# Kernel optimization log

Measured on AMD Instinct MI355X. Metric: run time of the kernel, lower is better.

The kernel has to match this reference:

```python
"""Hybrid parallel-head-group decoder trunk (4 layers).

Each layer: x += 0.5 * SwiGLU(RMSNorm(x));  x += W_out [pool | conformer-conv | sgu | ssd](RMSNorm(x) @ W_in);
x += 0.5 * SwiGLU(RMSNorm(x)); final RMSNorm.  All token mixers are causal.
Input x: (BATCH, SEQ, D_MODEL) float32.  Output: (BATCH, SEQ, D_MODEL).
"""
import jax, jax.numpy as jnp
from jax import lax
import numpy as np

D_MODEL = 2048
BATCH = 2
SEQ = 8192
DEPTH = 4

D_MIX = D_MODEL
W_POOL = D_MIX // 4
W_CONV = D_MIX // 4
W_SGU = D_MIX // 4
W_SSM = D_MIX - W_POOL - W_CONV - W_SGU
POOL_WINDOWS = (2, 4, 8, 16)
POOL_GROUP = W_POOL // len(POOL_WINDOWS)
CONV_WIDTH = 31
SGU_CHUNK = 128
SGU_HEADS = 4
SGU_HEAD_DIM = W_SGU // SGU_HEADS
SSM_HEAD_DIM = 64
SSM_HEADS = W_SSM // SSM_HEAD_DIM
SSM_GROUPS = 2
SSM_STATE = 128
SSM_CONV = 4
SSM_CHUNK = 128
SSM_CONV_DIM = W_SSM + 2 * SSM_GROUPS * SSM_STATE
D_FF = ((8 * D_MODEL // 3 + 255) // 256) * 256
IN_SIZES = (W_POOL, W_CONV, W_CONV, W_SGU, W_SGU, W_SSM, SSM_CONV_DIM, SSM_HEADS)
IN_COLS = sum(IN_SIZES)
EPS = 1e-6


def rmsnorm(x, g):
    xf = x.astype(jnp.float32)
    y = xf * lax.rsqrt(jnp.mean(xf * xf, axis=-1, keepdims=True) + EPS)
    return (y * g.astype(jnp.float32)).astype(x.dtype)


def layernorm(x, g, b):
    xf = x.astype(jnp.float32)
    mu = jnp.mean(xf, axis=-1, keepdims=True)
    var = jnp.mean(jnp.square(xf - mu), axis=-1, keepdims=True)
    y = (xf - mu) * lax.rsqrt(var + EPS)
    return (y * g.astype(jnp.float32) + b.astype(jnp.float32)).astype(x.dtype)


def swiglu(h, w_gate, w_up, w_down):
    return (jax.nn.silu(h @ w_gate) * (h @ w_up)) @ w_down


def causal_depthwise_conv(x, w, b):
    k, c = w.shape
    y = lax.conv_general_dilated(
        x, w[:, None, :].astype(x.dtype), window_strides=(1,), padding=[(k - 1, 0)],
        dimension_numbers=("NWC", "WIO", "NWC"), feature_group_count=c)
    return y + b


def pool_mixer(a, w, scale):
    bsz, s, _ = a.shape
    af = a.astype(jnp.float32).reshape(bsz, s, len(POOL_WINDOWS), POOL_GROUP)
    cs = jnp.cumsum(af, axis=1)
    outs = []
    for g, win in enumerate(POOL_WINDOWS):
        c = cs[:, :, g]
        shifted = jnp.pad(c, ((0, 0), (win, 0), (0, 0)))[:, :s]
        count = jnp.minimum(jnp.arange(1, s + 1), win).astype(jnp.float32)[None, :, None]
        outs.append((c - shifted) / count - af[:, :, g])
    p = jnp.stack(outs, axis=2).astype(a.dtype)
    y = jnp.einsum("bsgc,gcd->bsgd", p, w).reshape(bsz, s, W_POOL)
    return y * scale


def conv_module(val, gate, dw_w, dw_b, ln_g, ln_b, pw_w, pw_b):
    h = val * jax.nn.sigmoid(gate)
    h = causal_depthwise_conv(h, dw_w, dw_b)
    h = jax.nn.silu(layernorm(h, ln_g, ln_b))
    return h @ pw_w + pw_b


def sgu_mixer(u, v, ln_g, ln_b, w_s, b_s):
    bsz, s, _ = u.shape
    u = jax.nn.gelu(u)
    v = layernorm(jax.nn.gelu(v), ln_g, ln_b)
    nc = s // SGU_CHUNK
    vc = v.reshape(bsz, nc, SGU_CHUNK, SGU_HEADS, SGU_HEAD_DIM)
    mask = jnp.tril(jnp.ones((SGU_CHUNK, SGU_CHUNK), dtype=bool))
    ws = jnp.where(mask, w_s, jnp.zeros_like(w_s))
    g = jnp.einsum("hts,bcshd->bcthd", ws, vc) + b_s.T[None, None, :, :, None]
    return u * g.reshape(bsz, s, W_SGU)


def ssd_mixer(z, xbc, dt_raw, conv_w, conv_b, dt_bias, a_log, d_skip, norm_g):
    bsz, s, _ = z.shape
    H, P, N, Q = SSM_HEADS, SSM_HEAD_DIM, SSM_STATE, SSM_CHUNK
    rep = SSM_HEADS // SSM_GROUPS
    xbc = jax.nn.silu(causal_depthwise_conv(xbc, conv_w, conv_b))
    xs, bm, cm = jnp.split(xbc, [W_SSM, W_SSM + SSM_GROUPS * N], axis=-1)
    xs = xs.astype(jnp.float32).reshape(bsz, s, H, P)
    bm = jnp.repeat(bm.astype(jnp.float32).reshape(bsz, s, SSM_GROUPS, N), rep, axis=2)
    cm = jnp.repeat(cm.astype(jnp.float32).reshape(bsz, s, SSM_GROUPS, N), rep, axis=2)
    dt = jax.nn.softplus(dt_raw.astype(jnp.float32) + dt_bias.astype(jnp.float32))
    a = -jnp.exp(a_log.astype(jnp.float32))
    nc = s // Q
    x_c = (xs * dt[..., None]).reshape(bsz, nc, Q, H, P)
    b_c = bm.reshape(bsz, nc, Q, H, N)
    c_c = cm.reshape(bsz, nc, Q, H, N)
    a_cs = jnp.cumsum((dt * a).reshape(bsz, nc, Q, H).transpose(0, 3, 1, 2), axis=-1)
    mask = jnp.tril(jnp.ones((Q, Q), dtype=bool))
    seg = a_cs[..., :, None] - a_cs[..., None, :]
    decay = jnp.where(mask, jnp.exp(jnp.where(mask, seg, 0.0)), 0.0)
    scores = jnp.einsum("bclhn,bcshn->bhcls", c_c, b_c) * decay
    y_diag = jnp.einsum("bhcls,bcshp->bclhp", scores, x_c)
    decay_states = jnp.exp(a_cs[..., -1:] - a_cs)
    states = jnp.einsum("bclhn,bhcl,bclhp->bchpn", b_c, decay_states, x_c)
    chunk_decay = jnp.exp(a_cs[..., -1])

    def step(hstate, inp):
        s_c, dec_c = inp
        return hstate * dec_c[..., None, None] + s_c, hstate

    h0 = jnp.zeros((bsz, H, P, N), jnp.float32)
    _, prev = lax.scan(step, h0, (states.transpose(1, 0, 2, 3, 4), chunk_decay.transpose(2, 0, 1)))
    prev = prev.transpose(1, 0, 2, 3, 4)
    y_off = jnp.einsum("bclhn,bchpn,bhcl->bclhp", c_c, prev, jnp.exp(a_cs))
    y = (y_diag + y_off).reshape(bsz, s, H, P) + xs * d_skip.astype(jnp.float32)[:, None]
    y = y.reshape(bsz, s, W_SSM) * jax.nn.silu(z.astype(jnp.float32))
    yg = y.reshape(bsz, s, SSM_GROUPS, W_SSM // SSM_GROUPS)
    yg = yg * lax.rsqrt(jnp.mean(yg * yg, axis=-1, keepdims=True) + EPS)
    return (yg.reshape(bsz, s, W_SSM) * norm_g.astype(jnp.float32)).astype(z.dtype)


def setup_inputs(seed: int = 0) -> dict:
    key = jax.random.key(seed)
    ks = iter(jax.random.split(key, 40))
    f32 = jnp.float32

    def dense(shape, fan_in):
        return jax.random.normal(next(ks), shape, f32) * (fan_in ** -0.5)

    def gain(shape):
        return 1.0 + 0.02 * jax.random.normal(next(ks), shape, f32)

    def bias(shape):
        return 0.02 * jax.random.normal(next(ks), shape, f32)

    L = DEPTH
    x = jax.random.normal(next(ks), (BATCH, SEQ, D_MODEL), f32)
    ffn1_norm = gain((L, D_MODEL))
    ffn1_w_gate = dense((L, D_MODEL, D_FF), D_MODEL)
    ffn1_w_up = dense((L, D_MODEL, D_FF), D_MODEL)
    ffn1_w_down = dense((L, D_FF, D_MODEL), D_FF)
    mix_norm = gain((L, D_MODEL))
    w_in = dense((L, D_MODEL, IN_COLS), D_MODEL)
    pool_w = dense((L, len(POOL_WINDOWS), POOL_GROUP, POOL_GROUP), POOL_GROUP)
    pool_scale = 1.0 + 0.1 * jax.random.normal(next(ks), (L, W_POOL), f32)
    conv_dw_w = dense((L, CONV_WIDTH, W_CONV), CONV_WIDTH)
    conv_dw_b = bias((L, W_CONV))
    conv_ln_g = gain((L, W_CONV))
    conv_ln_b = bias((L, W_CONV))
    conv_pw_w = dense((L, W_CONV, W_CONV), W_CONV)
    conv_pw_b = bias((L, W_CONV))
    sgu_ln_g = gain((L, W_SGU))
    sgu_ln_b = bias((L, W_SGU))
    sgu_w_s = dense((L, SGU_HEADS, SGU_CHUNK, SGU_CHUNK), SGU_CHUNK)
    sgu_b = gain((L, SGU_HEADS, SGU_CHUNK))
    ssm_conv_w = dense((L, SSM_CONV, SSM_CONV_DIM), SSM_CONV)
    ssm_conv_b = bias((L, SSM_CONV_DIM))
    u = jax.random.uniform(next(ks), (L, SSM_HEADS), f32)
    dt0 = jnp.maximum(jnp.exp(u * (jnp.log(0.1) - jnp.log(0.001)) + jnp.log(0.001)), 1e-4)
    ssm_dt_bias = dt0 + jnp.log(-jnp.expm1(-dt0))
    ssm_a_log = jnp.log(jax.random.uniform(next(ks), (L, SSM_HEADS), f32, 1.0, 16.0))
    ssm_d = gain((L, SSM_HEADS))
    ssm_norm = gain((L, W_SSM))
    w_out = dense((L, D_MIX, D_MODEL), D_MIX)
    ffn2_norm = gain((L, D_MODEL))
    ffn2_w_gate = dense((L, D_MODEL, D_FF), D_MODEL)
    ffn2_w_up = dense((L, D_MODEL, D_FF), D_MODEL)
    ffn2_w_down = dense((L, D_FF, D_MODEL), D_FF)
    final_norm = gain((D_MODEL,))
    return {
        "x": x,
        "ffn1_norm": ffn1_norm, "ffn1_w_gate": ffn1_w_gate, "ffn1_w_up": ffn1_w_up, "ffn1_w_down": ffn1_w_down,
        "mix_norm": mix_norm, "w_in": w_in,
        "pool_w": pool_w, "pool_scale": pool_scale,
        "conv_dw_w": conv_dw_w, "conv_dw_b": conv_dw_b, "conv_ln_g": conv_ln_g, "conv_ln_b": conv_ln_b,
        "conv_pw_w": conv_pw_w, "conv_pw_b": conv_pw_b,
        "sgu_ln_g": sgu_ln_g, "sgu_ln_b": sgu_ln_b, "sgu_w_s": sgu_w_s, "sgu_b": sgu_b,
        "ssm_conv_w": ssm_conv_w, "ssm_conv_b": ssm_conv_b, "ssm_dt_bias": ssm_dt_bias,
        "ssm_a_log": ssm_a_log, "ssm_d": ssm_d, "ssm_norm": ssm_norm,
        "w_out": w_out,
        "ffn2_norm": ffn2_norm, "ffn2_w_gate": ffn2_w_gate, "ffn2_w_up": ffn2_w_up, "ffn2_w_down": ffn2_w_down,
        "final_norm": final_norm,
    }


def reference(x, ffn1_norm, ffn1_w_gate, ffn1_w_up, ffn1_w_down, mix_norm, w_in,
              pool_w, pool_scale, conv_dw_w, conv_dw_b, conv_ln_g, conv_ln_b, conv_pw_w, conv_pw_b,
              sgu_ln_g, sgu_ln_b, sgu_w_s, sgu_b, ssm_conv_w, ssm_conv_b, ssm_dt_bias, ssm_a_log,
              ssm_d, ssm_norm, w_out, ffn2_norm, ffn2_w_gate, ffn2_w_up, ffn2_w_down, final_norm):
    split_points = list(np.cumsum(IN_SIZES)[:-1])
    for l in range(DEPTH):
        h = rmsnorm(x, ffn1_norm[l])
        x = x + 0.5 * swiglu(h, ffn1_w_gate[l], ffn1_w_up[l], ffn1_w_down[l])
        h = rmsnorm(x, mix_norm[l])
        proj = h @ w_in[l]
        a, c_val, c_gate, s_u, s_v, m_z, m_xbc, m_dt = jnp.split(proj, split_points, axis=-1)
        y_a = pool_mixer(a, pool_w[l], pool_scale[l])
        y_b = conv_module(c_val, c_gate, conv_dw_w[l], conv_dw_b[l], conv_ln_g[l], conv_ln_b[l],
                          conv_pw_w[l], conv_pw_b[l])
        y_c = sgu_mixer(s_u, s_v, sgu_ln_g[l], sgu_ln_b[l], sgu_w_s[l], sgu_b[l])
        y_d = ssd_mixer(m_z, m_xbc, m_dt, ssm_conv_w[l], ssm_conv_b[l], ssm_dt_bias[l],
                        ssm_a_log[l], ssm_d[l], ssm_norm[l])
        y = jnp.concatenate([y_a, y_b.astype(y_a.dtype), y_c.astype(y_a.dtype), y_d.astype(y_a.dtype)], axis=-1)
        x = x + y @ w_out[l]
        h = rmsnorm(x, ffn2_norm[l])
        x = x + 0.5 * swiglu(h, ffn2_w_gate[l], ffn2_w_up[l], ffn2_w_down[l])
    return rmsnorm(x, final_norm)
```

## Files before the change

### kernel.hip

```cpp
#include <hip/hip_runtime.h>
#include <cstdio>
#include <cstdint>
namespace pg8 {
#define PG8_LAS __attribute__((address_space(3)))
typedef unsigned short bf16_t;
typedef short bf16x8 __attribute__((ext_vector_type(8)));
typedef float f32x4 __attribute__((ext_vector_type(4)));
typedef unsigned u32x4 __attribute__((ext_vector_type(4)));
constexpr int BM = 256, BK = 64, HALF = 128, HTB = HALF * BK * 2  , STAGE_BYTES = 8 * HTB, NXCD = 8, WGM = 8;

__host__ __device__ __forceinline__ int lds_byte(int r, int c) { const int st = (r >> 4) * 2 + (c >> 5), rr = r & 15, cc = c & 31, ob = rr * 64 + cc * 2; return st * 1024 + (ob ^ (((ob >> 9) & 1) << 5)); }
__host__ __device__ __forceinline__ void stage_rc(int b, int& R, int& C) { const int st = b / 1024, sb = b % 1024, swz = sb ^ (((sb >> 9) & 1) << 5); R = (st >> 1) * 16 + swz / 64; C = (st & 1) * 32 + (swz % 64) / 2; }
__host__ __device__ __forceinline__ int perm32(int rho) { const int n = rho >> 4, i = rho & 15; return 8 * (i >> 2) + 4 * n + (i & 3); }

struct Unit { int pm, pn; };
struct Gemm { const bf16_t* A; const bf16_t* Bt; int M, N, K; };

struct StaticOrder {
    int nM, nN, nwg, G, c, wgm;
    __host__ __device__ void init(int M, int N, int G_, int c_, int wgm_ = WGM) { nM = M / BM; nN = N / BM; nwg = nM * nN; G = G_; c = c_; wgm = wgm_; }
    __host__ __device__ bool next(int i, Unit& u) const {
        const long L = (long)i * G + c; if (L >= nwg) return false;
        int wgid = (int)L; { const int q = nwg / NXCD, r = nwg % NXCD, xcd = wgid % NXCD, off = wgid / NXCD; wgid = (xcd < r ? xcd * (q + 1) : r * (q + 1) + (xcd - r) * q) + off; }
        const int nig = wgm * nN, gid = wgid / nig, fm = gid * wgm, gsz = (nM - fm) < wgm ? (nM - fm) : wgm;
        u.pm = fm + ((wgid % nig) % gsz); u.pn = (wgid % nig) / gsz; return true;
    }
    __device__ __forceinline__ void a_ready(const Unit&) const {}
    __device__ __forceinline__ void done(const Unit&) const {}
};
__device__ __forceinline__ unsigned cvt_pk_bf16(float lo, float hi) { unsigned r; asm volatile("v_cvt_pk_bf16_f32 %0, %1, %2" : "=v"(r) : "v"(lo), "v"(hi)); return r; }
typedef float f32x2 __attribute__((ext_vector_type(2)));
typedef __bf16 bf16x2v __attribute__((ext_vector_type(2)));
__device__ __forceinline__ unsigned pkbf(f32x2 v) { return __builtin_bit_cast(unsigned, __builtin_convertvector(v, bf16x2v)); }
struct RowScale {
    const unsigned long long* SS; const PG8_LAS float* rt; int pm0;
    __device__ __forceinline__ void load(float (&rs)[2][4], const Unit& u, int wr, int fr) const {
        if (u.pm == pm0) {
#pragma unroll
            for (int ai = 0; ai < 2; ++ai)
#pragma unroll
                for (int m = 0; m < 4; ++m) rs[ai][m] = rt[wr * 64 + fr + ai * HALF + m * 16];
        } else {
            const int row0 = u.pm * BM + wr * 64 + fr;
#pragma unroll
            for (int ai = 0; ai < 2; ++ai)
#pragma unroll
                for (int m = 0; m < 4; ++m) rs[ai][m] = __builtin_amdgcn_rsqf((float)SS[row0 + ai * HALF + m * 16] * (1.0f / (2048.0f * 1048576.0f)) + 1e-6f);
        }
    }
};
struct EpiSwiGLU {
    static constexpr bool PERM = true, AFTER_DRAIN = false;
    bf16_t* O; int ldc; RowScale R;
    __device__ __forceinline__ void operator()(const f32x4 (&acc)[2][2][4][2], const Unit& u, int wr, int wc, int fr, int fq) const {
        const int row0 = u.pm * BM + wr * 64 + fr, col0 = u.pn * HALF + wc * 32 + 8 * fq;
        float rs[2][4]; R.load(rs, u, wr, fr);
#pragma unroll
        for (int ai = 0; ai < 2; ++ai)
#pragma unroll
            for (int m = 0; m < 4; ++m) { bf16_t* rowp = O + (size_t)(row0 + ai * HALF + m * 16) * ldc + col0;
                const float r = rs[ai][m], rr = r * r, rn = r * -1.44269504089f;
                unsigned wv[4];
#pragma unroll
                for (int n = 0; n < 2; ++n)
#pragma unroll
                    for (int jp = 0; jp < 2; ++jp) { const f32x2 a = {acc[ai][0][m][n][2 * jp], acc[ai][0][m][n][2 * jp + 1]}, b = {acc[ai][1][m][n][2 * jp], acc[ai][1][m][n][2 * jp + 1]};
                        const f32x2 t = a * b, ar = a * rn;
                        f32x2 e = {__builtin_amdgcn_exp2f(ar.x), __builtin_amdgcn_exp2f(ar.y)};
                        e = e + 1.0f;
                        const f32x2 sg = {__builtin_amdgcn_rcpf(e.x), __builtin_amdgcn_rcpf(e.y)};
                        wv[2 * n + jp] = pkbf((t * rr) * sg); }
                u32x4 w; w.x = wv[0]; w.y = wv[1]; w.z = wv[2]; w.w = wv[3];
                *(u32x4*)rowp = w; }
    }
};
struct EpiBf16Rs {
    static constexpr bool PERM = true, AFTER_DRAIN = false;
    bf16_t* O; int ldc; RowScale R;
    __device__ __forceinline__ void operator()(const f32x4 (&acc)[2][2][4][2], const Unit& u, int wr, int wc, int fr, int fq) const {
        const int row0 = u.pm * BM + wr * 64 + fr, col0 = u.pn * BM + wc * 32 + 8 * fq;
        float rs[2][4]; R.load(rs, u, wr, fr);
        const int mode = (u.pn == 4 || u.pn == 5) ? 1 : (u.pn >= 6 && u.pn <= 9) ? 3 : (u.pn == 10 || u.pn == 11) ? 2 : 0;
        const float ca = mode == 3 ? 1.5957691216f : 1.0f, cb = mode == 3 ? 0.0713548163f : 0.0f;
#pragma unroll
        for (int ai = 0; ai < 2; ++ai)
#pragma unroll
            for (int m = 0; m < 4; ++m) { bf16_t* rowp = O + (size_t)(row0 + ai * HALF + m * 16) * ldc + col0; const float r = rs[ai][m];
#pragma unroll
                for (int bj = 0; bj < 2; ++bj) { unsigned wv[4];
#pragma unroll
                    for (int n = 0; n < 2; ++n)
#pragma unroll
                        for (int jp = 0; jp < 2; ++jp) { f32x2 x = {acc[ai][bj][m][n][2 * jp], acc[ai][bj][m][n][2 * jp + 1]}; x = x * r;
                            if (mode != 0) { const f32x2 y = x * ((x * x) * cb + ca) * -1.44269504089f;
                                f32x2 e = {__builtin_amdgcn_exp2f(y.x), __builtin_amdgcn_exp2f(y.y)}; e = e + 1.0f;
                                const f32x2 sg = {__builtin_amdgcn_rcpf(e.x), __builtin_amdgcn_rcpf(e.y)};
                                x = mode == 1 ? sg : x * sg; }
                            wv[2 * n + jp] = pkbf(x); }
                    u32x4 w; w.x = wv[0]; w.y = wv[1]; w.z = wv[2]; w.w = wv[3];
                    *(u32x4*)(rowp + bj * HALF) = w; } }
    }
};
struct EpiResAdd {
    static constexpr bool PERM = true, AFTER_DRAIN = false;
    bf16_t* XB; int ldc; float s; unsigned long long* SS;
    __device__ __forceinline__ void operator()(const f32x4 (&acc)[2][2][4][2], const Unit& u, int wr, int wc, int fr, int fq) const {
        const int row0 = u.pm * BM + wr * 64 + fr, col0 = u.pn * BM + wc * 32 + 8 * fq;
        u32x4 o[2][4][2];
#pragma unroll
        for (int ai = 0; ai < 2; ++ai)
#pragma unroll
            for (int m = 0; m < 4; ++m)
#pragma unroll
                for (int bj = 0; bj < 2; ++bj) o[ai][m][bj] = *(const u32x4*)(XB + (size_t)(row0 + ai * HALF + m * 16) * ldc + col0 + bj * HALF);
#pragma unroll
        for (int ai = 0; ai < 2; ++ai)
#pragma unroll
            for (int m = 0; m < 4; ++m) { bf16_t* rowp = XB + (size_t)(row0 + ai * HALF + m * 16) * ldc + col0; float sq = 0.f;
#pragma unroll
                for (int bj = 0; bj < 2; ++bj) { const u32x4 ow = o[ai][m][bj]; const f32x4 a0 = acc[ai][bj][m][0] * s, a1 = acc[ai][bj][m][1] * s;
                    u32x4 w;
                    w.x = cvt_pk_bf16(__uint_as_float(ow.x << 16) + a0[0], __uint_as_float(ow.x & 0xffff0000u) + a0[1]); w.y = cvt_pk_bf16(__uint_as_float(ow.y << 16) + a0[2], __uint_as_float(ow.y & 0xffff0000u) + a0[3]);
                    w.z = cvt_pk_bf16(__uint_as_float(ow.z << 16) + a1[0], __uint_as_float(ow.z & 0xffff0000u) + a1[1]); w.w = cvt_pk_bf16(__uint_as_float(ow.w << 16) + a1[2], __uint_as_float(ow.w & 0xffff0000u) + a1[3]);
                    *(u32x4*)(rowp + bj * HALF) = w;
                    if (SS) {
#pragma unroll
                        for (int e = 0; e < 4; ++e) { const float lo = __uint_as_float(w[e] << 16), hi = __uint_as_float(w[e] & 0xffff0000u); sq += lo * lo + hi * hi; } } }
                if (SS) { sq += __shfl_xor(sq, 16); sq += __shfl_xor(sq, 32);
                    if (fq == 0) __hip_atomic_fetch_add(SS + row0 + ai * HALF + m * 16, (unsigned long long)(sq * 1048576.0f + 0.5f), __ATOMIC_RELAXED, __HIP_MEMORY_SCOPE_AGENT); } }
    }
};

template <class Epi, class Sched, bool ALIGN_EPI = false, bool SP2 = false>
__device__ __forceinline__ void gemm_phase(PG8_LAS unsigned char* lds_in, const Gemm g, const Sched& S, const Epi& E, const int wave0) {
    PG8_LAS unsigned char* lds = lds_in; asm volatile("" : "+s"(lds));
    int wid_ = wave0; asm volatile("" : "+s"(wid_));
    unsigned msk_ = ~0u; asm volatile("" : "+s"(msk_));
    const int lane = (int)__builtin_amdgcn_mbcnt_hi(msk_, __builtin_amdgcn_mbcnt_lo(msk_, 0u)), wid = wid_, tid = wid * 64 + lane, wr = wid >> 2, wc = wid & 3, fr = lane & 15, fq = lane >> 4;
    const int K = g.K, nt = K / BK;
    unsigned voffA[2], voffB[2];
#pragma unroll
    for (int i = 0; i < 2; ++i) { int R, C; stage_rc(tid * 16 + i * 8192, R, C); const int Rb = Epi::PERM ? ((R & ~31) + perm32(R & 31)) : R;
        voffA[i] = (unsigned)(R * K + C) * 2u; voffB[i] = (unsigned)(Rb * K + C) * 2u; }
    const size_t kstep = (size_t)(BK * 2);
    const size_t hstep = (size_t)HALF * K * 2;
    const size_t tstep = 2 * hstep;
    const unsigned ldsw = (unsigned)wid * 1024u;
    const int aoff = lds_byte(wr * 64 + fr, fq * 8), boff = lds_byte(wc * 32 + fr, fq * 8);
#define PG8_SA(b, h) (((b) * 2 + (h)) * HTB)
#define PG8_SB(b, h) ((4 + (b) * 2 + (h)) * HTB)
#define PG8_STAGE(bufoff, gbase, voff) do { _Pragma("unroll") for (int _i = 0; _i < 2; ++_i) \
        __builtin_amdgcn_global_load_lds((const unsigned*)((const char*)(gbase) + (voff)[_i]), (PG8_LAS unsigned*)(lds + (bufoff) + ldsw + _i * 8192), 16, 0, 0); } while (0)
#define PG8_LDA(dst, b, h) do { _Pragma("unroll") for (int m = 0; m < 4; ++m) _Pragma("unroll") for (int k = 0; k < 2; ++k) dst[m][k] = *(const PG8_LAS bf16x8*)(lds + PG8_SA(b, h) + aoff + m * 2048 + k * 1024); } while (0)
#define PG8_LDB(dst, b, h) do { _Pragma("unroll") for (int n = 0; n < 2; ++n) _Pragma("unroll") for (int k = 0; k < 2; ++k) dst[n][k] = *(const PG8_LAS bf16x8*)(lds + PG8_SB(b, h) + boff + n * 2048 + k * 1024); } while (0)
#define PG8_MMA(ai, bj, At, Bt) do { __builtin_amdgcn_s_setprio(1); _Pragma("unroll") for (int m = 0; m < 4; ++m) _Pragma("unroll") for (int n = 0; n < 2; ++n) _Pragma("unroll") for (int k = 0; k < 2; ++k) \
        acc[ai][bj][m][n] = __builtin_amdgcn_mfma_f32_16x16x32_bf16(Bt[n][k], At[m][k], acc[ai][bj][m][n], 0, 0, 0); __builtin_amdgcn_s_setprio(0); } while (0)
#define PG8_WAIT_V(n) asm volatile("s_waitcnt vmcnt(" #n ")" ::: "memory")
#define PG8_WAIT_L(n) asm volatile("s_waitcnt lgkmcnt(" #n ")" ::: "memory")
#define PG8_BAR __builtin_amdgcn_s_barrier()
#define PG8_SCHED __builtin_amdgcn_sched_barrier(0)
    Unit cur, nxt; int ui = 0;
    if (!S.next(0, cur)) return;
    f32x4 acc[2][2][4][2];
#pragma unroll
    for (int a = 0; a < 2; ++a)
#pragma unroll
        for (int b = 0; b < 2; ++b)
#pragma unroll
            for (int m = 0; m < 4; ++m)
#pragma unroll
                for (int n = 0; n < 2; ++n) acc[a][b][m][n] = (f32x4){0.f, 0.f, 0.f, 0.f};
    bf16x8 At[4][2], B0[2][2], B1[2][2];
    const char* cA = (const char*)g.A + (size_t)cur.pm * tstep; const char* cB = (const char*)g.Bt + (size_t)cur.pn * tstep;
    S.a_ready(cur);
    if constexpr (SP2) {
        PG8_STAGE(PG8_SB(0, 0), cB, voffB); PG8_STAGE(PG8_SB(0, 1), cB + hstep, voffB); PG8_STAGE(PG8_SA(0, 0), cA, voffA); PG8_STAGE(PG8_SA(0, 1), cA + hstep, voffA);
        if (wr == 1) PG8_BAR;
        PG8_WAIT_V(2); PG8_BAR;
        PG8_STAGE(PG8_SB(1, 0), cB + kstep, voffB); PG8_STAGE(PG8_SA(1, 0), cA + kstep, voffA); PG8_STAGE(PG8_SB(1, 1), cB + hstep + kstep, voffB);
        PG8_WAIT_V(6); PG8_BAR;
    } else {
        PG8_STAGE(PG8_SB(0, 0), cB, voffB); PG8_STAGE(PG8_SA(0, 0), cA, voffA); PG8_STAGE(PG8_SB(0, 1), cB + hstep, voffB); PG8_STAGE(PG8_SA(0, 1), cA + hstep, voffA);
        if (wr == 1) PG8_BAR;
        PG8_WAIT_V(4); PG8_BAR;
        PG8_STAGE(PG8_SB(1, 0), cB + kstep, voffB); PG8_STAGE(PG8_SA(1, 0), cA + kstep, voffA); PG8_STAGE(PG8_SB(1, 1), cB + hstep + kstep, voffB);
        PG8_WAIT_V(6); PG8_BAR;
    }
    for (;;) {
        const bool has_next = S.next(ui + 1, nxt);
        const char* nA = has_next ? (const char*)g.A + (size_t)nxt.pm * tstep : cA; const char* nB = has_next ? (const char*)g.Bt + (size_t)nxt.pn * tstep : cB;
        for (int t = 0; t < nt; t += 2) {
            const bool last = (t == nt - 2);
            const char* a1 = cA + (size_t)(t + 1) * kstep;
            const char* a2 = last ? nA : cA + (size_t)(t + 2) * kstep; const char* b2 = last ? nB : cB + (size_t)(t + 2) * kstep;
            const char* a3 = a2 + kstep; const char* b3 = b2 + kstep;
            if (last && has_next) S.a_ready(nxt);
            if constexpr (SP2) {
            PG8_LDB(B0, 0, 0); PG8_LDB(B1, 0, 1); PG8_SCHED; PG8_LDA(At, 0, 0); PG8_STAGE(PG8_SA(1, 1), a1 + hstep, voffA);
            PG8_WAIT_V(8); PG8_WAIT_L(0); PG8_BAR; PG8_MMA(0, 0, At, B0); PG8_MMA(0, 1, At, B1); PG8_BAR; PG8_SCHED;
            PG8_LDA(At, 0, 1); PG8_STAGE(PG8_SB(0, 0), b2, voffB); PG8_STAGE(PG8_SB(0, 1), b2 + hstep, voffB); PG8_STAGE(PG8_SA(0, 0), a2, voffA);
            PG8_WAIT_V(8); PG8_WAIT_L(0); PG8_BAR; PG8_MMA(1, 0, At, B0); PG8_MMA(1, 1, At, B1); PG8_BAR; PG8_SCHED;
            PG8_LDB(B0, 1, 0); PG8_LDB(B1, 1, 1); PG8_SCHED; PG8_LDA(At, 1, 0); PG8_STAGE(PG8_SA(0, 1), a2 + hstep, voffA);
            PG8_WAIT_V(8); PG8_WAIT_L(0); PG8_BAR; PG8_MMA(0, 0, At, B0); PG8_MMA(0, 1, At, B1); PG8_BAR; PG8_SCHED;
            PG8_LDA(At, 1, 1); PG8_STAGE(PG8_SB(1, 0), b3, voffB); PG8_STAGE(PG8_SB(1, 1), b3 + hstep, voffB); PG8_STAGE(PG8_SA(1, 0), a3, voffA);
            PG8_WAIT_V(8); PG8_WAIT_L(0); PG8_BAR; PG8_MMA(1, 0, At, B0); PG8_MMA(1, 1, At, B1); PG8_BAR; PG8_SCHED;
            } else {
            PG8_LDB(B0, 0, 0); PG8_SCHED; PG8_LDA(At, 0, 0); PG8_STAGE(PG8_SA(1, 1), a1 + hstep, voffA);
            PG8_WAIT_L(8); PG8_BAR; PG8_WAIT_L(0); PG8_MMA(0, 0, At, B0); PG8_BAR; PG8_SCHED;
            PG8_LDB(B1, 0, 1); PG8_STAGE(PG8_SB(0, 0), b2, voffB);
            PG8_BAR; PG8_WAIT_L(0); PG8_MMA(0, 1, At, B1); PG8_BAR;
            PG8_LDA(At, 0, 1); PG8_STAGE(PG8_SA(0, 0), a2, voffA);
            PG8_BAR; PG8_WAIT_L(0); PG8_MMA(1, 0, At, B0); PG8_BAR; PG8_SCHED;
            PG8_STAGE(PG8_SB(0, 1), b2 + hstep, voffB);
            PG8_WAIT_V(6); PG8_BAR; PG8_MMA(1, 1, At, B1); PG8_BAR;
            PG8_LDB(B0, 1, 0); PG8_SCHED; PG8_LDA(At, 1, 0); PG8_STAGE(PG8_SA(0, 1), a2 + hstep, voffA);
            PG8_WAIT_L(8); PG8_BAR; PG8_WAIT_L(0); PG8_MMA(0, 0, At, B0); PG8_BAR; PG8_SCHED;
            PG8_LDB(B1, 1, 1); PG8_STAGE(PG8_SB(1, 0), b3, voffB);
            PG8_BAR; PG8_WAIT_L(0); PG8_MMA(0, 1, At, B1); PG8_BAR;
            PG8_LDA(At, 1, 1); PG8_STAGE(PG8_SA(1, 0), a3, voffA);
            PG8_BAR; PG8_WAIT_L(0); PG8_MMA(1, 0, At, B0); PG8_BAR; PG8_SCHED;
            PG8_STAGE(PG8_SB(1, 1), b3 + hstep, voffB);
            PG8_WAIT_V(6); PG8_BAR; PG8_MMA(1, 1, At, B1); PG8_BAR;
            }
        }
        if constexpr (ALIGN_EPI) { if (wr == 0) PG8_BAR; }
        if constexpr (!Epi::AFTER_DRAIN) { E(acc, cur, wr, wc, fr, fq); S.done(cur); }
        if (!has_next) break;
#pragma unroll
        for (int a = 0; a < 2; ++a)
#pragma unroll
            for (int b = 0; b < 2; ++b)
#pragma unroll
                for (int m = 0; m < 4; ++m)
#pragma unroll
                    for (int n = 0; n < 2; ++n) acc[a][b][m][n] = (f32x4){0.f, 0.f, 0.f, 0.f};
        cur = nxt; cA = nA; cB = nB; ++ui;
        if constexpr (ALIGN_EPI) { if (wr == 1) PG8_BAR; }
    }
    PG8_WAIT_V(0);
    if constexpr (!ALIGN_EPI) { if (wr == 0) PG8_BAR; }
    PG8_BAR;
    if constexpr (Epi::AFTER_DRAIN) { E.fused(acc, cur, wr, wc, fr, fq, lds, wid, lane); S.done(cur); }
#undef PG8_SA
#undef PG8_SB
#undef PG8_STAGE
#undef PG8_LDA
#undef PG8_LDB
#undef PG8_MMA
#undef PG8_WAIT_V
#undef PG8_WAIT_L
#undef PG8_BAR
#undef PG8_SCHED
}
}

constexpr int NWAVES = 8;
constexpr int BATCH = 2, SEQ = 8192, D = 2048, FF = 5632, NL = 4;
constexpr int M = BATCH * SEQ;
constexpr int INC = 4104;
constexpr int PN = 4096;
constexpr int C_A = 0, C_CVAL = 512, C_CGATE = 1024, C_SU = 1536, C_SV = 2048, C_Z = 2560, C_XBC = 3072;
constexpr int Y_A = 0, Y_B = 512, Y_C = 1024, Y_D = 1536;
constexpr float EPS = 1e-6f;
constexpr int NCH = SEQ / 128;

constexpr size_t MiB = 1u << 20;
constexpr size_t WS_CTL = 0, CTL_ZERO_BYTES = 32768;
constexpr size_t SZ_WGU = (size_t)2 * FF * D * 2, SZ_WD = (size_t)D * FF * 2, SZ_WIN = (size_t)PN * D * 2, SZ_WOUT = (size_t)D * D * 2;
constexpr size_t WS_WGU = 1 * MiB;
constexpr size_t WS_WD = WS_WGU + 2 * NL * SZ_WGU;
constexpr size_t WS_WIN = WS_WD + 2 * NL * SZ_WD;
constexpr size_t WS_WOUT = WS_WIN + NL * SZ_WIN;
constexpr size_t WS_POOLW = WS_WOUT + NL * SZ_WOUT;
constexpr size_t WS_PWT = WS_POOLW + (size_t)NL * 4 * 128 * 128 * 2;
constexpr size_t WS_WSM = WS_PWT + (size_t)NL * 512 * 512 * 2;
constexpr size_t WS_WDT = WS_WSM + (size_t)NL * 4 * 128 * 128 * 2;
constexpr size_t WS_SS = WS_WDT + (size_t)NL * 16384 * 4;
constexpr size_t WS_H = WS_SS + (size_t)3 * NL * M * 8;
constexpr size_t WS_DT = WS_H + (size_t)M * D * 2;
constexpr size_t WS_R = WS_DT + (size_t)M * 8 * 4;
constexpr size_t WS_ACT = WS_R;
constexpr size_t WS_PROJ = WS_R;
constexpr size_t WS_Y = WS_PROJ + (size_t)M * PN * 2;
constexpr size_t WS_STATES = WS_Y + (size_t)M * D * 2;
constexpr size_t WS_PREV = WS_STATES + (size_t)BATCH * NCH * 8 * 64 * 128 * 4;
constexpr size_t WS_CD = WS_PREV + (size_t)BATCH * NCH * 8 * 64 * 128 * 2;
constexpr size_t WS_XBC = WS_CD + 4096;
constexpr size_t WS_ACS = WS_XBC + (size_t)M * 1024 * 2;
constexpr size_t WS_MIXEND = WS_ACS + (size_t)256 * 1024 * 4;
constexpr size_t WS_END = WS_MIXEND > WS_ACT + (size_t)M * FF * 2 ? WS_MIXEND : WS_ACT + (size_t)M * FF * 2;
static_assert(WS_XBC % 256 == 0 && WS_ACS % 256 == 0 && WS_WGU % 256 == 0 && WS_WD % 256 == 0 && WS_WIN % 256 == 0 && WS_H % 256 == 0 && WS_R % 256 == 0 && WS_Y % 256 == 0 && WS_STATES % 256 == 0 && WS_PREV % 256 == 0, "alignment");
constexpr int CW_TMO = 0, CW_CODE = 1;
constexpr int CW_BAR = 4096;

constexpr int RING_OFF = 0, RING_BYTES = 147456;
constexpr int LDSCTL_OFF = RING_BYTES, MISC_OFF = LDSCTL_OFF + 320;
constexpr int LDS_BYTES = 151552;
static_assert(MISC_OFF + 128 <= LDS_BYTES, "LDS map");

#define GAS __attribute__((address_space(1)))
#define LAS __attribute__((address_space(3)))
typedef unsigned short bf16;
typedef unsigned v4u __attribute__((ext_vector_type(4)));
typedef unsigned v2u __attribute__((ext_vector_type(2)));
typedef float f32x4 __attribute__((ext_vector_type(4)));
typedef float f32x2 __attribute__((ext_vector_type(2)));
typedef short bf16x8 __attribute__((ext_vector_type(8)));
typedef GAS unsigned gu32;
#define RLX_AGENT __ATOMIC_RELAXED, __HIP_MEMORY_SCOPE_AGENT
#define LDS_WAIT() asm volatile("s_waitcnt lgkmcnt(0)" ::: "memory")
#define VM_WAIT() asm volatile("s_waitcnt vmcnt(0)" ::: "memory")
typedef __bf16 bf16x2_t __attribute__((ext_vector_type(2)));
__device__ __forceinline__ unsigned pk2(float lo, float hi) { const f32x2 v = {lo, hi}; const bf16x2_t b = __builtin_convertvector(v, bf16x2_t); return __builtin_bit_cast(unsigned, b); }
__device__ __forceinline__ unsigned f2bf(float f) { return pk2(f, 0.0f) & 0xffffu; }
__device__ __forceinline__ float bflo(unsigned u) { return __builtin_bit_cast(float, u << 16); }
__device__ __forceinline__ float bfhi(unsigned u) { return __builtin_bit_cast(float, u & 0xffff0000u); }
__device__ __forceinline__ float bf2f(bf16 b) { return __builtin_bit_cast(float, ((unsigned)b) << 16); }
__device__ __forceinline__ void unpack8(const v4u& w, float (&o)[8]) { o[0] = bflo(w.x); o[1] = bfhi(w.x); o[2] = bflo(w.y); o[3] = bfhi(w.y); o[4] = bflo(w.z); o[5] = bfhi(w.z); o[6] = bflo(w.w); o[7] = bfhi(w.w); }
__device__ __forceinline__ float rcp_(float x) { return __builtin_amdgcn_rcpf(x); }
__device__ __forceinline__ float rsq_(float x) { return __builtin_amdgcn_rsqf(x); }
__device__ __forceinline__ float exp_(float x) { return __builtin_amdgcn_exp2f(x * 1.44269504089f); }
__device__ __forceinline__ float sigmoidf_(float x) { return rcp_(1.0f + exp_(-x)); }
__device__ __forceinline__ float siluf_(float x) { return x * rcp_(1.0f + exp_(-x)); }
__device__ __forceinline__ float gelu_tanh(float x) { const float y2 = -2.0f * 0.7978845608028654f * (x + 0.044715f * x * x * x); return x * rcp_(1.0f + exp_(y2)); }
__device__ __forceinline__ f32x4 mfma16(bf16x8 a, bf16x8 b, f32x4 c) { return __builtin_amdgcn_mfma_f32_16x16x32_bf16(a, b, c, 0, 0, 0); }
__device__ __forceinline__ bf16x8 ldsfrag(const LAS bf16* p) { return *(const LAS bf16x8*)p; }
__device__ __forceinline__ bf16x8 glbfrag(const bf16* p) { return *(const bf16x8*)p; }
__device__ __forceinline__ unsigned imgb_off(unsigned row, unsigned ch) { return 256u * row + 16u * (ch ^ (((row & 3u) << 2) | ((row >> 2) & 3u))); }
__device__ __forceinline__ unsigned imgb_tr(unsigned lane, unsigned c, unsigned ks, unsigned t) { const unsigned g = lane >> 4, qq = (lane & 15u) >> 2, p = lane & 3u; return imgb_off(32u * ks + 8u * g + 4u * t + qq, 2u * c + (p >> 1)) + 8u * (p & 1u); }
typedef short s16x4 __attribute__((ext_vector_type(4)));
__device__ __forceinline__ bf16x8 trfrag(const LAS unsigned char* img, unsigned lane, unsigned c, unsigned ks) {
    const s16x4 lo = __builtin_amdgcn_ds_read_tr16_b64_v4i16((LAS s16x4*)(img + imgb_tr(lane, c, ks, 0u)));
    const s16x4 hi = __builtin_amdgcn_ds_read_tr16_b64_v4i16((LAS s16x4*)(img + imgb_tr(lane, c, ks, 1u)));
    return __builtin_shufflevector(lo, hi, 0, 1, 2, 3, 4, 5, 6, 7);
}

#define XB_TMO      128
#define XB_XCNT(j)  (256  + 64 * (j))
#define XB_XSUB(j)  (1280 + 64 * (j))
#define XB_XGEN(j)  (2304 + 64 * (j))
#define XB_TOP      3328
#define XB_TOPGEN   3392
#define XCD_BAR_WORDS 3456
#define XB_SPIN_CAP (1u << 18)

__device__ __forceinline__ unsigned xb_ld(unsigned* p)              { return __hip_atomic_load(p, __ATOMIC_RELAXED, __HIP_MEMORY_SCOPE_AGENT); }
__device__ __forceinline__ unsigned xb_add(unsigned* p, unsigned v) { return __hip_atomic_fetch_add(p, v, __ATOMIC_RELAXED, __HIP_MEMORY_SCOPE_AGENT); }
__device__ __forceinline__ unsigned xb_xcc_id() { return (unsigned)__builtin_amdgcn_s_getreg((3 << 11) | 20) & 0xFu; }
#define XB_SPIN(cond, bar) do { unsigned _sp = 0; while (cond) { __builtin_amdgcn_s_sleep(1); \
    if ((++_sp & 255u) == 0u) { if (xb_ld(&(bar)[XB_TMO])) break; if (_sp > XB_SPIN_CAP) { atomicAdd(&(bar)[XB_TMO], 1u); break; } } } } while (0)

struct XcdBarrier {
    unsigned* bar; unsigned x; int w0;
    volatile LAS unsigned* st;
};

__device__ __forceinline__ XcdBarrier xcd_barrier_post(unsigned* bar, volatile LAS unsigned* st) {
    XcdBarrier b; b.bar = bar; b.x = xb_xcc_id(); b.st = st; b.w0 = 0;
    if (threadIdx.x == 0) st[2] = xb_add(&bar[XB_XCNT(b.x)], 1u);
    return b;
}
__device__ __forceinline__ void xcd_barrier_complete(unsigned* bar, unsigned x, unsigned& nloc, unsigned& nx) {
    const unsigned G = gridDim.x * gridDim.y * gridDim.z;
    unsigned sum, cnt, mine, sp = 0u;
    for (;;) {
        sum = 0u; cnt = 0u; mine = 0u;
#pragma unroll
        for (unsigned j = 0; j < 16; ++j) { const unsigned c = xb_ld(&bar[XB_XCNT(j)]); sum += c; cnt += (c > 0u) ? 1u : 0u; mine = (j == x) ? c : mine; }
        if (sum == G) break;
        __builtin_amdgcn_s_sleep(1);
        if ((++sp & 255u) == 0u) { if (xb_ld(&bar[XB_TMO])) break; if (sp > XB_SPIN_CAP) { atomicAdd(&bar[XB_TMO], 1u); break; } }
    }
    nloc = mine > 0u ? mine : 1u; nx = cnt > 0u ? cnt : 1u;
}

__device__ __forceinline__ void xcd_barrier(const XcdBarrier& b) {
    asm volatile("s_waitcnt vmcnt(0)" ::: "memory");
    __syncthreads();
    unsigned xm_ = ~0u; asm volatile("" : "+s"(xm_));
    int xw_ = b.w0; asm volatile("" : "+s"(xw_));
    if (xw_ == 0 && __builtin_amdgcn_mbcnt_hi(xm_, __builtin_amdgcn_mbcnt_lo(xm_, 0u)) == 0u) {
        unsigned* bar = b.bar;
        __builtin_amdgcn_s_waitcnt(0);
        unsigned nloc = b.st[0], nx = b.st[1];
        if (nloc == 0u) { xcd_barrier_complete(bar, b.x, nloc, nx); b.st[0] = nloc; b.st[1] = nx; }
        const unsigned old = xb_add(&bar[XB_XSUB(b.x)], 1u);
        const unsigned gen = old / nloc;
        if (old + 1u == (gen + 1u) * nloc) {
            __builtin_amdgcn_fence(__ATOMIC_RELEASE, "agent");
            asm volatile("s_waitcnt vmcnt(0)" ::: "memory");
            const unsigned og = xb_add(&bar[XB_TOP], 1u);
            const unsigned tg = og / nx;
            if (og + 1u == (tg + 1u) * nx) xb_add(&bar[XB_TOPGEN], 1u);
            else XB_SPIN(xb_ld(&bar[XB_TOPGEN]) == tg, bar);
            __builtin_amdgcn_fence(__ATOMIC_ACQUIRE, "agent");
            xb_add(&bar[XB_XGEN(b.x)], 1u);
            asm volatile("s_waitcnt vmcnt(0)" ::: "memory");
        } else {
            XB_SPIN(xb_ld(&bar[XB_XGEN(b.x)]) == gen, bar);
            __builtin_amdgcn_fence(__ATOMIC_ACQUIRE, "agent");
            asm volatile("s_waitcnt vmcnt(0)" ::: "memory");
        }
    }
    __syncthreads();
}


struct Frame {
    LAS unsigned char* lds;
    volatile LAS unsigned* MISC;
    gu32* ctl;
    int G, wave0, vb;
};
struct Ids { int tid, lane, wave; };
__device__ __forceinline__ LAS unsigned char* fresh_lds(LAS unsigned char* p) { asm volatile("" : "+s"(p)); return p; }
__device__ __forceinline__ int fresh_lane() { unsigned m = ~0u; asm volatile("" : "+s"(m)); return (int)__builtin_amdgcn_mbcnt_hi(m, __builtin_amdgcn_mbcnt_lo(m, 0u)); }
__device__ __forceinline__ Ids fresh_ids(const Frame& F) { Ids r; r.lane = fresh_lane(); int w_ = F.wave0; asm volatile("" : "+s"(w_)); r.wave = w_; r.tid = r.wave * 64 + r.lane; return r; }
__device__ __forceinline__ void wave_sum4(float (&v)[4]) {
#pragma unroll
    for (int o = 1; o < 64; o <<= 1) { float t[4];
#pragma unroll
        for (int i = 0; i < 4; ++i) t[i] = __shfl_xor(v[i], o);
#pragma unroll
        for (int i = 0; i < 4; ++i) v[i] += t[i]; }
}
__device__ __forceinline__ float wave_sum(float v) {
#pragma unroll
    for (int o = 1; o < 64; o <<= 1) v += __shfl_xor(v, o);
    return v;
}

__device__ __forceinline__ void transpose_item(const float* W, int ldw, int KD, bf16* WT, int drow0, int k0, int n0, LAS float* scr, int lane, const float* kscale) {
    const int c = lane & 7;
    f32x4 g0 = {1.f, 1.f, 1.f, 1.f}, g1 = {1.f, 1.f, 1.f, 1.f};
    if (kscale) { g0 = *(const f32x4*)(kscale + k0 + 8 * c); g1 = *(const f32x4*)(kscale + k0 + 8 * c + 4); }
#pragma unroll 8
    for (int i = 0; i < 32; ++i) { const int kk = 2 * i + (lane >> 5); scr[kk * 33 + (lane & 31)] = W[(size_t)(k0 + kk) * ldw + n0 + (lane & 31)]; }
    LDS_WAIT(); asm volatile("" ::: "memory");
#pragma unroll
    for (int j = 0; j < 4; ++j) { const int n = (lane >> 3) + 8 * j; const LAS float* s = scr + (8 * c) * 33 + n;
        v4u o; o.x = pk2(s[0 * 33] * g0.x, s[1 * 33] * g0.y); o.y = pk2(s[2 * 33] * g0.z, s[3 * 33] * g0.w); o.z = pk2(s[4 * 33] * g1.x, s[5 * 33] * g1.y); o.w = pk2(s[6 * 33] * g1.z, s[7 * 33] * g1.w);
        *(GAS v4u*)(WT + (size_t)(drow0 + n) * KD + k0 + 8 * c) = o; }
    LDS_WAIT(); asm volatile("" ::: "memory");
}
struct Ptrs {
    const float *x, *ffn_norm[2], *ffn_wg[2], *ffn_wu[2], *ffn_wd[2], *mix_norm, *w_in, *pool_w, *pool_scale, *cdw_w, *cdw_b, *cln_g, *cln_b, *cpw_w, *cpw_b,
        *sln_g, *sln_b, *sgu_ws, *sgu_b, *ssm_cw, *ssm_cb, *ssm_dtb, *ssm_alog, *ssm_d, *ssm_norm, *w_out, *final_norm;
    float* X;
    bf16 *Wgu, *Wd, *Win, *Wout, *PoolW, *PwT, *WsM, *H, *ACT, *PROJ, *Y, *PREV;
    float *DT, *STATES, *CD, *ACS, *WDT;
    unsigned long long* SS;
    bf16* XBC;
};
constexpr int PTR_OFF = MISC_OFF + 128;
static_assert(PTR_OFF + 33 * 8 <= LDS_BYTES, "LDS map");
__device__ __forceinline__ unsigned long long ldq(const LAS unsigned char* tbl, int i) { const LAS unsigned* t = (const LAS unsigned*)(tbl + PTR_OFF) + 2 * i;
    return ((unsigned long long)(unsigned)__builtin_amdgcn_readfirstlane((int)t[1]) << 32) | (unsigned long long)(unsigned)__builtin_amdgcn_readfirstlane((int)t[0]); }
__device__ __forceinline__ const float* inp(const LAS unsigned char* F, int i) { return (const float*)(const GAS float*)ldq(F, i); }
__device__ __forceinline__ int fresh_vb(const Frame& F) { int b = F.vb; asm volatile("" : "+s"(b)); return b; }
__device__ __forceinline__ int fresh_bid() { int b = blockIdx.x; asm volatile("" : "+s"(b)); return b; }
__device__ __forceinline__ Ptrs load_ptrs(const Frame& Fr) {
    const LAS unsigned char* F = Fr.lds; asm volatile("" : "+s"(F));
    Ptrs P;
    P.x = inp(F, 0);
    P.ffn_norm[0] = inp(F, 1); P.ffn_wg[0] = inp(F, 2); P.ffn_wu[0] = inp(F, 3); P.ffn_wd[0] = inp(F, 4);
    P.mix_norm = inp(F, 5); P.w_in = inp(F, 6); P.pool_w = inp(F, 7); P.pool_scale = inp(F, 8);
    P.cdw_w = inp(F, 9); P.cdw_b = inp(F, 10); P.cln_g = inp(F, 11); P.cln_b = inp(F, 12); P.cpw_w = inp(F, 13); P.cpw_b = inp(F, 14);
    P.sln_g = inp(F, 15); P.sln_b = inp(F, 16); P.sgu_ws = inp(F, 17); P.sgu_b = inp(F, 18);
    P.ssm_cw = inp(F, 19); P.ssm_cb = inp(F, 20); P.ssm_dtb = inp(F, 21); P.ssm_alog = inp(F, 22); P.ssm_d = inp(F, 23); P.ssm_norm = inp(F, 24);
    P.w_out = inp(F, 25);
    P.ffn_norm[1] = inp(F, 26); P.ffn_wg[1] = inp(F, 27); P.ffn_wu[1] = inp(F, 28); P.ffn_wd[1] = inp(F, 29);
    P.final_norm = inp(F, 30);
    P.X = (float*)(GAS float*)ldq(F, 31);
    unsigned char* ws = (unsigned char*)(GAS unsigned char*)ldq(F, 32);
    P.Wgu = (bf16*)(ws + WS_WGU); P.Wd = (bf16*)(ws + WS_WD); P.Win = (bf16*)(ws + WS_WIN); P.Wout = (bf16*)(ws + WS_WOUT);
    P.PoolW = (bf16*)(ws + WS_POOLW); P.PwT = (bf16*)(ws + WS_PWT); P.WsM = (bf16*)(ws + WS_WSM);
    P.H = (bf16*)(ws + WS_H); P.ACT = (bf16*)(ws + WS_ACT); P.PROJ = (bf16*)(ws + WS_PROJ); P.Y = (bf16*)(ws + WS_Y); P.PREV = (bf16*)(ws + WS_PREV);
    P.DT = (float*)(ws + WS_DT); P.STATES = (float*)(ws + WS_STATES); P.CD = (float*)(ws + WS_CD); P.ACS = (float*)(ws + WS_ACS); P.WDT = (float*)(ws + WS_WDT); P.SS = (unsigned long long*)(ws + WS_SS); P.XBC = (bf16*)(ws + WS_XBC);
    return P;
}
constexpr int IT_FFN = (D / 64) * (FF / 32);
constexpr int IT_WIN = (D / 64) * (PN / 32), IT_WOUT = (D / 64) * (D / 32);
constexpr int IT_PW = (512 / 64) * (512 / 32);
constexpr int IT_LAYER = 6 * IT_FFN + IT_WIN + IT_WOUT + IT_PW, IT_ALL = NL * IT_LAYER;
#define TI_DECODE(it_, W_, WT_, KS_, ldw_, KD_, dr_, k0_, n0_) do { \
        const int l_ = (it_) / IT_LAYER; int r_ = (it_) % IT_LAYER; \
        if (r_ < 6 * IT_FFN) { \
            const int f_ = r_ / (3 * IT_FFN); r_ -= f_ * 3 * IT_FFN; const int which_ = r_ / IT_FFN; r_ -= which_ * IT_FFN; \
            if (which_ < 2) {     \
                const int nblk_ = FF / 32, kb_ = r_ / nblk_, nb_ = r_ % nblk_, nn_ = 32 * nb_; \
                W_ = (which_ == 0 ? (f_ ? P.ffn_wg[1] : P.ffn_wg[0]) : (f_ ? P.ffn_wu[1] : P.ffn_wu[0])) + (size_t)l_ * D * FF; \
                WT_ = P.Wgu + (size_t)(l_ * 2 + f_) * (2 * FF) * D; KS_ = (f_ ? P.ffn_norm[1] : P.ffn_norm[0]) + (size_t)l_ * D; \
                ldw_ = FF; KD_ = D; dr_ = (nn_ >> 7) * 256 + (which_ ? 128 : 0) + (nn_ & 127); k0_ = 64 * kb_; n0_ = nn_; \
            } else {              \
                const int nblk_ = D / 32, kb_ = r_ / nblk_, nb_ = r_ % nblk_; \
                W_ = (f_ ? P.ffn_wd[1] : P.ffn_wd[0]) + (size_t)l_ * FF * D; WT_ = P.Wd + (size_t)(l_ * 2 + f_) * D * FF; KS_ = nullptr; \
                ldw_ = D; KD_ = FF; dr_ = 32 * nb_; k0_ = 64 * kb_; n0_ = 32 * nb_; } \
        } else { r_ -= 6 * IT_FFN; \
            if (r_ < IT_WIN) { const int nblk_ = PN / 32, kb_ = r_ / nblk_, nb_ = r_ % nblk_;     \
                W_ = P.w_in + (size_t)l_ * D * INC; WT_ = P.Win + (size_t)l_ * PN * D; KS_ = P.mix_norm + (size_t)l_ * D; ldw_ = INC; KD_ = D; dr_ = 32 * nb_; k0_ = 64 * kb_; n0_ = 32 * nb_; \
            } else if (r_ < IT_WIN + IT_WOUT) { r_ -= IT_WIN; const int nblk_ = D / 32, kb_ = r_ / nblk_, nb_ = r_ % nblk_; \
                W_ = P.w_out + (size_t)l_ * D * D; WT_ = P.Wout + (size_t)l_ * D * D; KS_ = nullptr; ldw_ = D; KD_ = D; dr_ = 32 * nb_; k0_ = 64 * kb_; n0_ = 32 * nb_; \
            } else { r_ -= IT_WIN + IT_WOUT; const int nblk_ = 512 / 32, kb_ = r_ / nblk_, nb_ = r_ % nblk_;         \
                W_ = P.cpw_w + (size_t)l_ * 512 * 512; WT_ = P.PwT + (size_t)l_ * 512 * 512; KS_ = nullptr; ldw_ = 512; KD_ = 512; dr_ = 32 * nb_; k0_ = 64 * kb_; n0_ = 32 * nb_; } } } while (0)
#define TI_LOAD(v_, g0_, g1_, W_, KS_, ldw_, k0_, n0_) do { const float* wp_ = W_ + (size_t)(k0_ + (I.lane >> 3)) * ldw_ + n0_ + 4 * (I.lane & 7); \
        _Pragma("unroll") for (int i_ = 0; i_ < 8; ++i_) v_[i_] = *(const f32x4*)(wp_ + (size_t)(8 * i_) * ldw_); \
        g0_ = (f32x4){1.f, 1.f, 1.f, 1.f}; g1_ = g0_; if (KS_) { g0_ = *(const f32x4*)(KS_ + k0_ + 8 * (I.lane & 7)); g1_ = *(const f32x4*)(KS_ + k0_ + 8 * (I.lane & 7) + 4); } } while (0)
__device__ __forceinline__ void convert_range(Frame& F, const int ib, const int ie, const int gw, const int NGW) {
    __syncthreads();
    const Ptrs P = load_ptrs(F); const Ids I = fresh_ids(F);
    LAS unsigned char* const L = fresh_lds(F.lds);
    LAS float* scr = (LAS float*)(L + RING_OFF + I.wave * 16384);
    const float* tW = nullptr; const float* tKS = nullptr; int tldw = 0, tn0 = 0;
    bf16* cWT = nullptr; int cKD = 0, cdr = 0, ck0 = 0; f32x4 v[8]; f32x4 g0 = {1.f, 1.f, 1.f, 1.f}, g1 = g0;
    bf16* aWT = nullptr; int aKD = 0, adr = 0, ak0 = 0; f32x4 va[8]; f32x4 ga0 = g0, ga1 = g0;
#pragma unroll
    for (int i = 0; i < 8; ++i) { v[i] = (f32x4){0.f, 0.f, 0.f, 0.f}; va[i] = v[i]; }
    int it = ib + gw;
    if (it < ie) { TI_DECODE(it, tW, cWT, tKS, tldw, cKD, cdr, ck0, tn0); TI_LOAD(v, g0, g1, tW, tKS, tldw, ck0, tn0); }
    if (it + NGW < ie) { TI_DECODE(it + NGW, tW, aWT, tKS, tldw, aKD, adr, ak0, tn0); TI_LOAD(va, ga0, ga1, tW, tKS, tldw, ak0, tn0); }
#pragma unroll 1
    while (it < ie) {
        const int nx2 = it + 2 * NGW;
        bf16* bWT = nullptr; int bKD = 0, bdr = 0, bk0 = 0; f32x4 vb[8]; f32x4 gb0 = {1.f, 1.f, 1.f, 1.f}, gb1 = gb0;
#pragma unroll
        for (int i = 0; i < 8; ++i) vb[i] = (f32x4){0.f, 0.f, 0.f, 0.f};
        if (nx2 < ie) { TI_DECODE(nx2, tW, bWT, tKS, tldw, bKD, bdr, bk0, tn0); TI_LOAD(vb, gb0, gb1, tW, tKS, tldw, bk0, tn0); }
#pragma unroll
        for (int i = 0; i < 8; ++i) { LAS float* wq = scr + (8 * i + (I.lane >> 3)) * 33 + 4 * (I.lane & 7); wq[0] = v[i].x; wq[1] = v[i].y; wq[2] = v[i].z; wq[3] = v[i].w; }
        LDS_WAIT(); asm volatile("" ::: "memory");
        { const int c = I.lane & 7;
#pragma unroll
          for (int j = 0; j < 4; ++j) { const int n = (I.lane >> 3) + 8 * j; const LAS float* sp = scr + (8 * c) * 33 + n;
              v4u o; o.x = pk2(sp[0 * 33] * g0.x, sp[1 * 33] * g0.y); o.y = pk2(sp[2 * 33] * g0.z, sp[3 * 33] * g0.w); o.z = pk2(sp[4 * 33] * g1.x, sp[5 * 33] * g1.y); o.w = pk2(sp[6 * 33] * g1.z, sp[7 * 33] * g1.w);
              *(GAS v4u*)(cWT + (size_t)(cdr + n) * cKD + ck0 + 8 * c) = o; } }
        LDS_WAIT(); asm volatile("" ::: "memory");
#pragma unroll
        for (int i = 0; i < 8; ++i) { v[i] = va[i]; va[i] = vb[i]; }
        g0 = ga0; g1 = ga1; cWT = aWT; cKD = aKD; cdr = adr; ck0 = ak0;
        ga0 = gb0; ga1 = gb1; aWT = bWT; aKD = bKD; adr = bdr; ak0 = bk0; it += NGW;
    }
    __syncthreads();
}
__device__ __forceinline__ void prologue_small(Frame& F) {
    const Ptrs P = load_ptrs(F); const Ids I = fresh_ids(F);
    const int gt = fresh_bid() * (NWAVES * 64) + I.tid, NGT = F.G * NWAVES * 64;
    for (int i = gt; i < NL * 4 * 128 * 128; i += NGT) {
        const int c = i & 127, d = (i >> 7) & 127, lg = i >> 14;
        P.PoolW[i] = (bf16)f2bf(P.pool_w[((size_t)lg * 128 + c) * 128 + d] * P.pool_scale[(size_t)lg * 128 + d]);
        P.WsM[i] = (bf16)f2bf(c <= d ? P.sgu_ws[i] : 0.0f);
    }
    for (int i = gt; i < (3 * NL - 1) * M; i += NGT) P.SS[M + i] = 0ull;
    for (int i = gt; i < NL * 16384; i += NGT) {
        const int l = i >> 14, rem = i & 16383, k = rem >> 3, j8 = rem & 7, ln = (k >> 2) & 63, j = k >> 8, ii = k & 3, slot = (j * 4 + ii) * 64 + ln;
        P.WDT[(size_t)l * 16384 + (j8 >> 2) * 8192 + slot * 4 + (j8 & 3)] = P.mix_norm[(size_t)l * D + k] * P.w_in[((size_t)l * D + k) * INC + PN + j8];
    }
}

constexpr int RP_FIRST = 0, RP_DT = 1, RP_FINAL = 2;
template <int MODE>
__device__ __forceinline__ void row_phase(Frame& F, const float* xin, bf16* XB, unsigned long long* SS0, const float* gain, float* outf, const float* wdt  , float* DT) {
    const Ids I = fresh_ids(F);
    const int gw = fresh_bid() * NWAVES + I.wave, NGW = F.G * NWAVES;
    LAS unsigned char* const L = fresh_lds(F.lds);
    LAS float* wlA = (LAS float*)(L + RING_OFF);
    LAS float* wlB = (LAS float*)(L + RING_OFF + 32768);
    if (MODE == RP_DT) {
        __syncthreads();
        v4u tb[8];
#pragma unroll
        for (int i = 0; i < 8; ++i) tb[i] = *(const v4u*)(wdt + (size_t)(I.tid + 512 * i) * 4);
#pragma unroll
        for (int i = 0; i < 8; ++i) *(LAS v4u*)(wlA + (I.tid + 512 * i) * 4) = tb[i];
        __syncthreads();
    }
    f32x4 g[8];
    if (MODE == RP_FINAL) {
#pragma unroll
        for (int j = 0; j < 8; ++j) g[j] = ((const f32x4*)gain)[I.lane + 64 * j]; }
    if (MODE == RP_FIRST) {
        f32x4 nx[8];
        if (gw < M) { const f32x4* xr = (const f32x4*)(xin + (size_t)gw * D) + I.lane;
#pragma unroll
            for (int j = 0; j < 8; ++j) nx[j] = xr[64 * j]; }
#pragma unroll 1
        for (int m = gw; m < M; m += NGW) {
            f32x4 v[8];
#pragma unroll
            for (int j = 0; j < 8; ++j) v[j] = nx[j];
            if (m + NGW < M) { const f32x4* xr = (const f32x4*)(xin + (size_t)(m + NGW) * D) + I.lane;
#pragma unroll
                for (int j = 0; j < 8; ++j) nx[j] = xr[64 * j]; }
            float ss = 0.f; v2u* o8 = (v2u*)(XB + (size_t)m * D) + I.lane;
#pragma unroll
            for (int j = 0; j < 8; ++j) { v2u w; w.x = pk2(v[j].x, v[j].y); w.y = pk2(v[j].z, v[j].w); o8[64 * j] = w;
                const float a = bflo(w.x), b = bfhi(w.x), c = bflo(w.y), d = bfhi(w.y); ss += (a * a + b * b) + (c * c + d * d); }
            ss = wave_sum(ss);
            if (I.lane == 0) SS0[m] = (unsigned long long)(ss * 1048576.0f + 0.5f);
        }
    } else {
        v2u nx[8];
        if (gw < M) { const v2u* xr = (const v2u*)(XB + (size_t)gw * D) + I.lane;
#pragma unroll
            for (int j = 0; j < 8; ++j) nx[j] = xr[64 * j]; }
#pragma unroll 1
        for (int m = gw; m < M; m += NGW) {
            f32x4 v[8]; float ss = 0.f;
#pragma unroll
            for (int j = 0; j < 8; ++j) { v[j] = (f32x4){bflo(nx[j].x), bfhi(nx[j].x), bflo(nx[j].y), bfhi(nx[j].y)}; ss += (v[j].x * v[j].x + v[j].y * v[j].y) + (v[j].z * v[j].z + v[j].w * v[j].w); }
            if (m + NGW < M) { const v2u* xr = (const v2u*)(XB + (size_t)(m + NGW) * D) + I.lane;
#pragma unroll
                for (int j = 0; j < 8; ++j) nx[j] = xr[64 * j]; }
            const float rstd = 1.0f / sqrtf(wave_sum(ss) * (1.0f / D) + EPS);
            if (MODE == RP_DT) {
                f32x4 a0 = {0.f, 0.f, 0.f, 0.f}, a1 = {0.f, 0.f, 0.f, 0.f};
#pragma unroll
                for (int j = 0; j < 8; ++j) { asm volatile("" ::: "memory");
#pragma unroll
                    for (int i = 0; i < 4; ++i) { const int slot = (j * 4 + i) * 64 + I.lane; const f32x4 w0 = *(const LAS f32x4*)(wlA + slot * 4), w1 = *(const LAS f32x4*)(wlB + slot * 4); const float xv = v[j][i]; a0 += w0 * xv; a1 += w1 * xv; } }
                float r8[8] = {a0.x, a0.y, a0.z, a0.w, a1.x, a1.y, a1.z, a1.w};
#pragma unroll
                for (int e = 0; e < 8; ++e) r8[e] = wave_sum(r8[e]) * rstd;
                if (I.lane == 0) { f32x4* dp = (f32x4*)(DT + (size_t)m * 8); dp[0] = (f32x4){r8[0], r8[1], r8[2], r8[3]}; dp[1] = (f32x4){r8[4], r8[5], r8[6], r8[7]}; }
            } else { f32x4* o = (f32x4*)(outf + (size_t)m * D) + I.lane;
#pragma unroll
                for (int j = 0; j < 8; ++j) o[64 * j] = v[j] * rstd * g[j]; }
        }
    }
}

__device__ __forceinline__ int pc32(int b, int i) { return 32 * (i >> 2) + 4 * b + (i & 3); }
__device__ __forceinline__ int pc16(int b, int i) { return 16 * (i >> 2) + 4 * b + (i & 3); }
__device__ __forceinline__ void pool_unit(Frame& F, int l, int u) {
    __syncthreads();
    const Ptrs P = load_ptrs(F); const Ids I = fresh_ids(F); LAS unsigned char* const L = fresh_lds(F.lds);
    LAS bf16* RAW = (LAS bf16*)(L + RING_OFF);
    LAS bf16* Pl = (LAS bf16*)(L + RING_OFF + 80896);
    static_assert(80896 + 64 * 520 * 2 <= RING_BYTES, "pool LDS map");
    const int m0 = u * 64, pos0 = m0 & (SEQ - 1);
    const int r = I.lane & 15, q = I.lane >> 4, gq = I.wave >> 1, ch = (I.wave & 1) * 64;
    {
        v4u rw[10];
#pragma unroll
        for (int i = 0; i < 10; ++i) { const int it = I.tid + 512 * i, jr = it >> 6, cg = it & 63; rw[i] = (v4u){0u, 0u, 0u, 0u};
            if (it < 79 * 64 && pos0 + jr - 15 >= 0) rw[i] = *(const v4u*)(P.PROJ + (size_t)(m0 + jr - 15) * PN + C_A + cg * 8); }
#pragma unroll
        for (int i = 0; i < 10; ++i) { const int it = I.tid + 512 * i; if (it < 79 * 64) *(LAS v4u*)(RAW + (it >> 6) * 512 + (it & 63) * 8) = rw[i]; }
    }
    bf16x8 wf[4][4];
    { const bf16* Wt = P.PoolW + (size_t)(l * 4 + gq) * 128 * 128 + q * 8;
#pragma unroll
      for (int ks = 0; ks < 4; ++ks)
#pragma unroll
          for (int b = 0; b < 4; ++b) wf[ks][b] = glbfrag(Wt + (size_t)(ch + pc16(b, r)) * 128 + ks * 32); }
    __syncthreads();
    { const int win = 2 << gq, th = I.wave & 1;
#pragma unroll 1
      for (int i = 0; i < 8; ++i) { const int it = I.lane + 64 * i, t = 32 * th + (it >> 4), c = it & 15, pos = pos0 + t;
          const LAS bf16* rp = RAW + (t + 15) * 512 + gq * 128 + c * 8;
          float cur[8], sum[8]; { const v4u w = *(const LAS v4u*)rp; unpack8(w, cur); }
#pragma unroll
          for (int e = 0; e < 8; ++e) sum[e] = cur[e];
#pragma unroll 1
          for (int k = 1; k < win; ++k) { const v4u w = *(const LAS v4u*)(rp - k * 512); float x[8]; unpack8(w, x);
#pragma unroll
              for (int e = 0; e < 8; ++e) sum[e] += x[e]; }
          const float inv = rcp_((float)(pos + 1 < win ? pos + 1 : win));
          v4u o; o.x = pk2(sum[0] * inv - cur[0], sum[1] * inv - cur[1]); o.y = pk2(sum[2] * inv - cur[2], sum[3] * inv - cur[3]);
          o.z = pk2(sum[4] * inv - cur[4], sum[5] * inv - cur[5]); o.w = pk2(sum[6] * inv - cur[6], sum[7] * inv - cur[7]);
          *(LAS v4u*)(Pl + t * 520 + gq * 128 + c * 8) = o; } }
    __syncthreads();
#pragma unroll 1
    for (int a = 0; a < 4; ++a) {
        f32x4 acc[4];
#pragma unroll
        for (int b = 0; b < 4; ++b) acc[b] = (f32x4){0.f, 0.f, 0.f, 0.f};
#pragma unroll
        for (int ks = 0; ks < 4; ++ks) { const bf16x8 af = ldsfrag(Pl + (a * 16 + r) * 520 + gq * 128 + ks * 32 + q * 8);
#pragma unroll
            for (int b = 0; b < 4; ++b) acc[b] = mfma16(wf[ks][b], af, acc[b]); }
        bf16* yp = P.Y + (size_t)(m0 + a * 16 + r) * D + Y_A + gq * 128 + ch + 16 * q;
        v4u o0, o1; o0.x = pk2(acc[0].x, acc[0].y); o0.y = pk2(acc[0].z, acc[0].w); o0.z = pk2(acc[1].x, acc[1].y); o0.w = pk2(acc[1].z, acc[1].w);
        o1.x = pk2(acc[2].x, acc[2].y); o1.y = pk2(acc[2].z, acc[2].w); o1.z = pk2(acc[3].x, acc[3].y); o1.w = pk2(acc[3].z, acc[3].w);
        *(v4u*)yp = o0; *(v4u*)(yp + 8) = o1; }
}

template <int COPY> __device__ __forceinline__ void conv_unit(Frame& F, int l, int u) {
    __syncthreads();
    const Ptrs P = load_ptrs(F); const Ids I = fresh_ids(F); LAS unsigned char* const L = fresh_lds(F.lds);
    LAS bf16* GL = (LAS bf16*)(L + RING_OFF);
    LAS float* CO = (LAS float*)(L + RING_OFF + 65536);
    const int m0 = u * 32, pos0 = m0 & (SEQ - 1);
    const int cp = I.tid & 255, th = I.tid >> 8;
    f32x2 w[31];
#pragma unroll
    for (int k = 0; k < 31; ++k) w[k] = *(const f32x2*)(P.cdw_w + ((size_t)l * 31 + k) * 512 + 2 * cp);
    const f32x2 b2 = *(const f32x2*)(P.cdw_b + (size_t)l * 512 + 2 * cp);
    {
        v4u vv[8], gg[8];
#pragma unroll
        for (int i = 0; i < 8; ++i) { const int it = I.tid + 512 * i, jr = it >> 6, cg = it & 63;
            vv[i] = (v4u){0u, 0u, 0u, 0u}; gg[i] = (v4u){0u, 0u, 0u, 0u};
            if (it < 62 * 64 && pos0 + jr - 30 >= 0) { const bf16* rowp = P.PROJ + (size_t)(m0 + jr - 30) * PN + cg * 8; vv[i] = *(const v4u*)(rowp + C_CVAL); gg[i] = *(const v4u*)(rowp + C_CGATE); } }
#pragma unroll
        for (int i = 0; i < 8; ++i) { const int it = I.tid + 512 * i, jr = it >> 6, cg = it & 63;
            if (it < 62 * 64) { float a[8], b[8]; unpack8(vv[i], a); unpack8(gg[i], b);
                v4u o; o.x = pk2(a[0] * b[0], a[1] * b[1]); o.y = pk2(a[2] * b[2], a[3] * b[3]);
                o.z = pk2(a[4] * b[4], a[5] * b[5]); o.w = pk2(a[6] * b[6], a[7] * b[7]);
                *(LAS v4u*)(GL + jr * 512 + cg * 8) = o; } }
    }
    __syncthreads();
    {
#pragma unroll 1
        for (int g8 = 0; g8 < 2; ++g8) { const int t0 = 16 * th + 8 * g8;
            f32x2 acc[8] = {b2, b2, b2, b2, b2, b2, b2, b2};
            const LAS bf16* gp = GL + t0 * 512 + 2 * cp;
            unsigned gw[38];
#pragma unroll
            for (int j = 0; j < 38; ++j) gw[j] = *(const LAS unsigned*)(gp + j * 512);
#pragma unroll
            for (int j = 0; j < 38; ++j) { const f32x2 gv = {bflo(gw[j]), bfhi(gw[j])};
#pragma unroll
                for (int t = 0; t < 8; ++t) { const int k = j - t; if (k >= 0 && k <= 30) acc[t] += w[k] * gv; } }
#pragma unroll
            for (int t = 0; t < 8; ++t) *(LAS f32x2*)(CO + (t0 + t) * 516 + 2 * cp) = acc[t]; }
    }
    const int r = I.lane & 15, q = I.lane >> 4, n0 = I.wave * 64;
    const bf16* Wt = P.PwT + (size_t)l * 512 * 512 + q * 8;
    bf16x8 wA[4][4], wB[4][4];
#define CV_LOAD(dst, s) do { _Pragma("unroll") for (int ks = 0; ks < 4; ++ks) _Pragma("unroll") for (int b = 0; b < 4; ++b) dst[ks][b] = glbfrag(Wt + (size_t)(n0 + pc16(b, r)) * 512 + ((s) * 4 + ks) * 32); } while (0)
    const f32x4 lg0 = *(const f32x4*)(P.cln_g + (size_t)l * 512 + I.lane * 4), lg1 = *(const f32x4*)(P.cln_g + (size_t)l * 512 + 256 + I.lane * 4);
    const f32x4 lb0 = *(const f32x4*)(P.cln_b + (size_t)l * 512 + I.lane * 4), lb1 = *(const f32x4*)(P.cln_b + (size_t)l * 512 + 256 + I.lane * 4);
    CV_LOAD(wA, 0); CV_LOAD(wB, 1);
    const float* pbp = P.cpw_b + (size_t)l * 512 + n0 + 16 * q;
    const f32x4 pb0 = *(const f32x4*)pbp, pb1 = *(const f32x4*)(pbp + 4), pb2 = *(const f32x4*)(pbp + 8), pb3 = *(const f32x4*)(pbp + 12);
    __syncthreads();
    {
        f32x4 x0[4], x1[4]; float sm[4];
#pragma unroll
        for (int i = 0; i < 4; ++i) { const int t = I.wave * 4 + i;
            x0[i] = *(const LAS f32x4*)(CO + t * 516 + I.lane * 4); x1[i] = *(const LAS f32x4*)(CO + t * 516 + 256 + I.lane * 4);
            sm[i] = (x0[i].x + x0[i].y) + (x0[i].z + x0[i].w) + (x1[i].x + x1[i].y) + (x1[i].z + x1[i].w); }
        wave_sum4(sm);
#pragma unroll
        for (int i = 0; i < 4; ++i) { const float mean = sm[i] * (1.0f / 512.0f);
            x0[i] = x0[i] - mean; x1[i] = x1[i] - mean;
            sm[i] = (x0[i].x * x0[i].x + x0[i].y * x0[i].y) + (x0[i].z * x0[i].z + x0[i].w * x0[i].w) + (x1[i].x * x1[i].x + x1[i].y * x1[i].y) + (x1[i].z * x1[i].z + x1[i].w * x1[i].w); }
        wave_sum4(sm);
        asm volatile("" ::: "memory");
#pragma unroll
        for (int i = 0; i < 4; ++i) { const int t = I.wave * 4 + i;
            const float rstd = rsq_(sm[i] * (1.0f / 512.0f) + EPS);
            const f32x4 y0 = x0[i] * rstd * lg0 + lb0, y1 = x1[i] * rstd * lg1 + lb1;
            v2u o0, o1; o0.x = pk2(siluf_(y0.x), siluf_(y0.y)); o0.y = pk2(siluf_(y0.z), siluf_(y0.w)); o1.x = pk2(siluf_(y1.x), siluf_(y1.y)); o1.y = pk2(siluf_(y1.z), siluf_(y1.w));
            LAS bf16* hrow = (LAS bf16*)(CO + t * 516);
            *(LAS v2u*)(hrow + I.lane * 4) = o0; *(LAS v2u*)(hrow + 256 + I.lane * 4) = o1; }
    }
    __syncthreads();
    const LAS bf16* HN = (const LAS bf16*)CO;
    f32x4 acc[2][4];
#pragma unroll
    for (int a = 0; a < 2; ++a)
#pragma unroll
        for (int b = 0; b < 4; ++b) acc[a][b] = (f32x4){0.f, 0.f, 0.f, 0.f};
#define CV_MMA(src, s) do { _Pragma("unroll") for (int ks = 0; ks < 4; ++ks) { const bf16x8 a0 = ldsfrag(HN + r * 1032 + ((s) * 4 + ks) * 32 + q * 8), a1 = ldsfrag(HN + (16 + r) * 1032 + ((s) * 4 + ks) * 32 + q * 8); \
        _Pragma("unroll") for (int b = 0; b < 4; ++b) { acc[0][b] = mfma16(src[ks][b], a0, acc[0][b]); acc[1][b] = mfma16(src[ks][b], a1, acc[1][b]); } } } while (0)
    CV_MMA(wA, 0); CV_LOAD(wA, 2); CV_MMA(wB, 1); CV_LOAD(wB, 3); CV_MMA(wA, 2); CV_MMA(wB, 3);
#undef CV_LOAD
#undef CV_MMA
#pragma unroll
    for (int a = 0; a < 2; ++a) { bf16* yp = P.Y + (size_t)(m0 + a * 16 + r) * D + Y_B + n0 + 16 * q;
        const f32x4 v0 = acc[a][0] + pb0, v1 = acc[a][1] + pb1, v2 = acc[a][2] + pb2, v3 = acc[a][3] + pb3;
        v4u o0, o1; o0.x = pk2(v0.x, v0.y); o0.y = pk2(v0.z, v0.w); o0.z = pk2(v1.x, v1.y); o0.w = pk2(v1.z, v1.w); o1.x = pk2(v2.x, v2.y); o1.y = pk2(v2.z, v2.w); o1.z = pk2(v3.x, v3.y); o1.w = pk2(v3.z, v3.w);
        *(v4u*)yp = o0; *(v4u*)(yp + 8) = o1; }
}

__device__ __forceinline__ void sgu_unit(Frame& F, int l, int u) {
    __syncthreads();
    const Ptrs P = load_ptrs(F); const Ids I = fresh_ids(F); LAS unsigned char* const L = fresh_lds(F.lds);
    LAS unsigned char* VI = L + RING_OFF;
    LAS bf16* RAWV = (LAS bf16*)(L + RING_OFF + 65536);
    const int hp = u & 1, ck = u >> 1, m0 = ck * 128;
    {
        float lg[8], lb[8];
        { const f32x4 g0 = *(const f32x4*)(P.sln_g + (size_t)l * 512 + I.lane * 8), g1 = *(const f32x4*)(P.sln_g + (size_t)l * 512 + I.lane * 8 + 4);
          const f32x4 b0 = *(const f32x4*)(P.sln_b + (size_t)l * 512 + I.lane * 8), b1 = *(const f32x4*)(P.sln_b + (size_t)l * 512 + I.lane * 8 + 4);
          lg[0] = g0.x; lg[1] = g0.y; lg[2] = g0.z; lg[3] = g0.w; lg[4] = g1.x; lg[5] = g1.y; lg[6] = g1.z; lg[7] = g1.w;
          lb[0] = b0.x; lb[1] = b0.y; lb[2] = b0.z; lb[3] = b0.w; lb[4] = b1.x; lb[5] = b1.y; lb[6] = b1.z; lb[7] = b1.w; }
        v4u rw[16];
#pragma unroll
        for (int i = 0; i < 16; ++i) { const int it = I.tid + 512 * i; rw[i] = *(const v4u*)(P.PROJ + (size_t)(m0 + (it >> 6)) * PN + C_SV + (it & 63) * 8); }
#pragma unroll
        for (int hf = 0; hf < 2; ++hf) {
            if (hf) __syncthreads();
#pragma unroll
            for (int i = 0; i < 8; ++i) { const int it = I.tid + 512 * i; *(LAS v4u*)(RAWV + (it >> 6) * 512 + (it & 63) * 8) = rw[hf * 8 + i]; }
            __syncthreads();
#pragma unroll 1
            for (int i = 0; i < 8; i += 2) { const int rl = I.wave * 8 + i, s = hf * 64 + rl;
                float x0[8], x1[8]; { const v4u w0 = *(const LAS v4u*)(RAWV + rl * 512 + I.lane * 8), w1 = *(const LAS v4u*)(RAWV + (rl + 1) * 512 + I.lane * 8); unpack8(w0, x0); unpack8(w1, x1); }
                float s0 = 0.f, q0 = 0.f, s1 = 0.f, q1 = 0.f;
#pragma unroll
                for (int e = 0; e < 8; ++e) {   s0 += x0[e]; q0 += x0[e] * x0[e]; s1 += x1[e]; q1 += x1[e] * x1[e]; }
#pragma unroll
                for (int o = 1; o < 64; o <<= 1) { s0 += __shfl_xor(s0, o); q0 += __shfl_xor(q0, o); s1 += __shfl_xor(s1, o); q1 += __shfl_xor(q1, o); }
                const float mean0 = s0 * (1.0f / 512.0f), mean1 = s1 * (1.0f / 512.0f);
                const float rstd0 = rsq_(fmaxf(q0 * (1.0f / 512.0f) - mean0 * mean0, 0.f) + EPS), rstd1 = rsq_(fmaxf(q1 * (1.0f / 512.0f) - mean1 * mean1, 0.f) + EPS);
                if ((I.lane >> 5) == hp) { const int hh = (I.lane & 31) >> 4, chn = I.lane & 15;
                    float y0[8], y1[8];
#pragma unroll
                    for (int e = 0; e < 8; ++e) { y0[e] = (x0[e] - mean0) * rstd0 * lg[e] + lb[e]; y1[e] = (x1[e] - mean1) * rstd1 * lg[e] + lb[e]; }
                    v4u o0, o1; o0.x = pk2(y0[0], y0[1]); o0.y = pk2(y0[2], y0[3]); o0.z = pk2(y0[4], y0[5]); o0.w = pk2(y0[6], y0[7]); o1.x = pk2(y1[0], y1[1]); o1.y = pk2(y1[2], y1[3]); o1.z = pk2(y1[4], y1[5]); o1.w = pk2(y1[6], y1[7]);
                    *(LAS v4u*)(VI + hh * 32768 + imgb_off(s, chn)) = o0; *(LAS v4u*)(VI + hh * 32768 + imgb_off(s + 1, chn)) = o1; }
            }
        }
    }
    __syncthreads();
    const int r = I.lane & 15, q = I.lane >> 4, t0 = I.wave * 16, t = t0 + r;
    bf16x8 wfa[2][4]; v2u uua[2][8]; float bsa[2];
#pragma unroll
    for (int hh = 0; hh < 2; ++hh) { const int h = 2 * hp + hh;
        const bf16* Ws = P.WsM + (size_t)(l * 4 + h) * 128 * 128 + (size_t)t * 128 + q * 8;
        const bf16* urow = P.PROJ + (size_t)(m0 + t) * PN + C_SU + h * 128 + 4 * q;
#pragma unroll
        for (int ks = 0; ks < 4; ++ks) wfa[hh][ks] = glbfrag(Ws + ks * 32);
#pragma unroll
        for (int c = 0; c < 8; ++c) uua[hh][c] = *(const v2u*)(urow + 16 * c);
        bsa[hh] = P.sgu_b[(size_t)(l * 4 + h) * 128 + t]; }
#pragma unroll
    for (int hh = 0; hh < 2; ++hh) { const int h = 2 * hp + hh;
        const bf16x8 (&wf)[4] = wfa[hh]; const v2u (&uu)[8] = uua[hh]; const float bs = bsa[hh];
        f32x4 G[8];
#pragma unroll
        for (int c = 0; c < 8; ++c) G[c] = (f32x4){0.f, 0.f, 0.f, 0.f};
#pragma unroll
        for (int ks = 0; ks < 4; ++ks)
#pragma unroll
            for (int c = 0; c < 8; ++c) G[c] = mfma16(trfrag(VI + hh * 32768, I.lane, c, ks), wf[ks], G[c]);
        bf16* yrow = P.Y + (size_t)(m0 + t) * D + Y_C + h * 128 + 4 * q;
#pragma unroll
        for (int c = 0; c < 8; ++c) { const float uv[4] = {bflo(uu[c].x), bfhi(uu[c].x), bflo(uu[c].y), bfhi(uu[c].y)};
            v2u o; o.x = pk2(uv[0] * (G[c][0] + bs), uv[1] * (G[c][1] + bs)); o.y = pk2(uv[2] * (G[c][2] + bs), uv[3] * (G[c][3] + bs));
            *(v2u*)(yrow + 16 * c) = o; }
    }
}

__device__ __forceinline__ void ssd_dt(Frame& F, const Ptrs& P, int l, int m0, int g, LAS float* acs, LAS float* dts, LAS float* tot) {
    const Ids I = fresh_ids(F);
    const int hh = I.tid >> 7, li = I.tid & 127, head = 4 * g + hh, half = I.wave & 1;
    const float dtr = P.DT[(size_t)(m0 + li) * 8 + head] + P.ssm_dtb[l * 8 + head];
    const float dtv = fmaxf(dtr, 0.f) + log1pf(expf(-fabsf(dtr)));
    float v = dtv * -expf(P.ssm_alog[l * 8 + head]);
#pragma unroll
    for (int o = 1; o < 64; o <<= 1) { const float t = __shfl_up(v, o); if (I.lane >= o) v += t; }
    if (I.lane == 63) tot[I.wave] = v;
    __syncthreads();
    if (half) v += tot[I.wave - 1];
    acs[hh * 128 + li] = v; dts[hh * 128 + li] = dtv;
    __syncthreads();
}
__device__ __forceinline__ void conv4_item(const Ptrs& P, int l, int m, int pos, int ch0, float (&o)[8]) {
    const float* cb = P.ssm_cb + (size_t)l * 1024 + ch0; const float* cw = P.ssm_cw + (size_t)l * 4096 + ch0;
    { const f32x4 b0 = *(const f32x4*)cb, b1 = *(const f32x4*)(cb + 4); o[0] = b0.x; o[1] = b0.y; o[2] = b0.z; o[3] = b0.w; o[4] = b1.x; o[5] = b1.y; o[6] = b1.z; o[7] = b1.w; }
#pragma unroll
    for (int k = 0; k < 4; ++k) if (pos - 3 + k >= 0) {
        const v4u w = *(const v4u*)(P.PROJ + (size_t)(m - 3 + k) * PN + C_XBC + ch0); float x[8]; unpack8(w, x);
        const f32x4 w0 = *(const f32x4*)(cw + k * 1024), w1 = *(const f32x4*)(cw + k * 1024 + 4);
        o[0] += w0.x * x[0]; o[1] += w0.y * x[1]; o[2] += w0.z * x[2]; o[3] += w0.w * x[3]; o[4] += w1.x * x[4]; o[5] += w1.y * x[5]; o[6] += w1.z * x[6]; o[7] += w1.w * x[7]; }
#pragma unroll
    for (int e = 0; e < 8; ++e) o[e] = siluf_(o[e]);
}
constexpr int SA_BI = 0, SA_XI = 32768, SA_ACS = 98304, SA_DTS = 100352, SA_TOT = 102400;
constexpr int SSD_CM = 0, SSD_BM = 34816, SSD_XI = 69632, SSD_ACS = 135168, SSD_DTS = 137216;
static_assert(SSD_DTS + 2048 <= RING_BYTES && SA_TOT + 64 <= RING_BYTES, "SSD LDS map");
__device__ __forceinline__ void ssdA_unit(Frame& F, int l, int u) {
    __syncthreads();
    const Ptrs P = load_ptrs(F); const Ids I = fresh_ids(F); LAS unsigned char* const L = fresh_lds(F.lds);
    LAS unsigned char* BI = L + RING_OFF + SA_BI;
    LAS unsigned char* XI = L + RING_OFF + SA_XI;
    LAS float* acs = (LAS float*)(L + RING_OFF + SA_ACS); LAS float* dts = (LAS float*)(L + RING_OFF + SA_DTS); LAS float* tot = (LAS float*)(L + RING_OFF + SA_TOT);
    const int g = u & 1, ck = u >> 1, b = ck >> 6, c = ck & 63, m0 = ck * 128, pos0 = c * 128;
    ssd_dt(F, P, l, m0, g, acs, dts, tot);
    { float* ag = P.ACS + (size_t)u * 1024; ag[I.tid] = acs[I.tid]; ag[512 + I.tid] = dts[I.tid]; }
    if (I.tid < 4) P.CD[(size_t)(b * NCH + c) * 8 + 4 * g + I.tid] = exp_(acs[I.tid * 128 + 127]);
#pragma unroll 4
    for (int i = 0; i < 16; ++i) {
        const int it = I.tid + 512 * i; int li, cg, ch0;
        if (i < 8) { li = it >> 5; cg = it & 31; ch0 = g * 256 + cg * 8; }
        else { const int j = it - (i < 12 ? 4096 : 6144); li = j >> 4; cg = j & 15; ch0 = (i < 12 ? 512 : 768) + g * 128 + cg * 8; }
        float o[8]; conv4_item(P, l, m0 + li, pos0 + li, ch0, o);
        v4u w; w.x = pk2(o[0], o[1]); w.y = pk2(o[2], o[3]); w.z = pk2(o[4], o[5]); w.w = pk2(o[6], o[7]);
        *(v4u*)(P.XBC + (size_t)(m0 + li) * 1024 + ch0) = w;
        if (i < 8) { const int hh = cg >> 3; const float fac = dts[hh * 128 + li] * exp_(acs[hh * 128 + 127] - acs[hh * 128 + li]);
            v4u ws; ws.x = pk2(o[0] * fac, o[1] * fac); ws.y = pk2(o[2] * fac, o[3] * fac); ws.z = pk2(o[4] * fac, o[5] * fac); ws.w = pk2(o[6] * fac, o[7] * fac);
            *(LAS v4u*)(XI + (hh >> 1) * 32768 + imgb_off(li, cg & 15)) = ws; }
        else if (i < 12) *(LAS v4u*)(BI + imgb_off(li, cg)) = w;
    }
    __syncthreads();
    const int r = I.lane & 15, q = I.lane >> 4, hh = I.wave >> 1, ph = (I.wave & 1) * 32;
    const LAS unsigned char* XIh = XI + (hh >> 1) * 32768; const int cx = (hh & 1) * 4 + (ph >> 4);
    f32x4 acc[2][8];
#pragma unroll
    for (int a = 0; a < 2; ++a)
#pragma unroll
        for (int n = 0; n < 8; ++n) acc[a][n] = (f32x4){0.f, 0.f, 0.f, 0.f};
#pragma unroll
    for (int ks = 0; ks < 4; ++ks) { const bf16x8 x0 = trfrag(XIh, I.lane, cx, ks), x1 = trfrag(XIh, I.lane, cx + 1, ks);
#pragma unroll
        for (int n = 0; n < 8; ++n) { const bf16x8 bn = trfrag(BI, I.lane, n, ks); acc[0][n] = mfma16(bn, x0, acc[0][n]); acc[1][n] = mfma16(bn, x1, acc[1][n]); } }
    float* st = P.STATES + ((size_t)((b * NCH + c) * 8 + 4 * g + hh) * 64) * 128;
#pragma unroll
    for (int a = 0; a < 2; ++a)
#pragma unroll
        for (int n = 0; n < 8; ++n) *(f32x4*)(st + (size_t)(ph + a * 16 + r) * 128 + n * 16 + 4 * q) = acc[a][n];
}
__device__ __forceinline__ void ssd_scan(Frame& F) {
    const Ptrs P = load_ptrs(F); const Ids I = fresh_ids(F);
    const int gt = fresh_bid() * (NWAVES * 64) + I.tid, NGT = F.G * NWAVES * 64;
#pragma unroll 1
    for (int e = gt; e < BATCH * 8 * 64 * 128; e += NGT) { const int pn = e & 8191, h = (e >> 13) & 7, b = e >> 16;
        float hs = 0.f;
#pragma unroll 1
        for (int c0 = 0; c0 < NCH; c0 += 32) {
            float sv[32], cd[32];
#pragma unroll
            for (int c = 0; c < 32; ++c) { sv[c] = P.STATES[((size_t)((b * NCH + c0 + c) * 8 + h) * 8192) + pn]; cd[c] = P.CD[(size_t)(b * NCH + c0 + c) * 8 + h]; }
#pragma unroll
            for (int c = 0; c < 32; ++c) { P.PREV[((size_t)((b * NCH + c0 + c) * 8 + h) * 8192) + pn] = (bf16)f2bf(hs); hs = hs * cd[c] + sv[c]; }
        }
    }
}
__device__ __forceinline__ void ssdC_unit(Frame& F, int l, int u) {
    __syncthreads();
    const Ptrs P = load_ptrs(F); const Ids I = fresh_ids(F); LAS unsigned char* const L = fresh_lds(F.lds);
    LAS bf16* CM = (LAS bf16*)(L + RING_OFF + SSD_CM);
    LAS bf16* BM = (LAS bf16*)(L + RING_OFF + SSD_BM);
    LAS unsigned char* XI = L + RING_OFF + SSD_XI;
    LAS float* acs = (LAS float*)(L + RING_OFF + SSD_ACS); LAS float* dts = (LAS float*)(L + RING_OFF + SSD_DTS);
    const int g = u & 1, ck = u >> 1, b = ck >> 6, c = ck & 63, m0 = ck * 128;
    const float dsk0 = P.ssm_d[l * 8 + 4 * g], dsk1 = P.ssm_d[l * 8 + 4 * g + 1], dsk2 = P.ssm_d[l * 8 + 4 * g + 2], dsk3 = P.ssm_d[l * 8 + 4 * g + 3];
    { const float* ag = P.ACS + (size_t)u * 1024; acs[I.tid] = ag[I.tid]; dts[I.tid] = ag[512 + I.tid]; }
    {
        v4u w[16];
#pragma unroll
        for (int i = 0; i < 16; ++i) { const int it = I.tid + 512 * i; int li, ch0;
            if (i < 8) { li = it >> 5; ch0 = g * 256 + (it & 31) * 8; } else { const int j = it - (i < 12 ? 4096 : 6144); li = j >> 4; ch0 = (i < 12 ? 512 : 768) + g * 128 + (j & 15) * 8; }
            w[i] = *(const v4u*)(P.XBC + (size_t)(m0 + li) * 1024 + ch0); }
#pragma unroll
        for (int i = 0; i < 16; ++i) { const int it = I.tid + 512 * i;
            if (i < 8) { const int li = it >> 5, cg = it & 31; *(LAS v4u*)(XI + (cg >> 4) * 32768 + imgb_off(li, cg & 15)) = w[i]; }
            else { const int j = it - (i < 12 ? 4096 : 6144), li = j >> 4, cg = j & 15; *(LAS v4u*)((i < 12 ? BM : CM) + li * 136 + cg * 8) = w[i]; } }
    }
    __syncthreads();
    const int r = I.lane & 15, q = I.lane >> 4, l0 = I.wave * 16, li = l0 + r;
    bf16x8 cf[4]; f32x4 cb[8];
#pragma unroll
    for (int n = 0; n < 8; ++n) cb[n] = (f32x4){0.f, 0.f, 0.f, 0.f};
#pragma unroll
    for (int ks = 0; ks < 4; ++ks) { cf[ks] = ldsfrag(CM + li * 136 + ks * 32 + q * 8);
#pragma unroll
        for (int n = 0; n < 8; ++n) cb[n] = mfma16(ldsfrag(BM + (n * 16 + r) * 136 + ks * 32 + q * 8), cf[ks], cb[n]); }
    __syncthreads();
    LAS bf16* Sw = BM + l0 * 136;
    float ssq = 0.f;
    const bf16* zrow = P.PROJ + (size_t)(m0 + li) * PN + C_Z + g * 256 + 4 * q;
    bf16* yrow = P.Y + (size_t)(m0 + li) * D + Y_D + g * 256 + 4 * q;
    const bf16* pv0 = P.PREV + ((size_t)((b * NCH + c) * 8 + 4 * g) * 64) * 128 + (size_t)r * 128 + q * 8;
    bf16x8 pf[4][4]; v2u zf[4];
#pragma unroll
    for (int cc = 0; cc < 4; ++cc) { zf[cc] = *(const v2u*)(zrow + cc * 16);
#pragma unroll
        for (int ks = 0; ks < 4; ++ks) pf[cc][ks] = glbfrag(pv0 + (size_t)cc * 16 * 128 + ks * 32); }
#pragma unroll 1
    for (int hh = 0; hh < 4; ++hh) { const int head = 4 * g + hh;
        bf16x8 cpf[4][4]; v2u czf[4];
#pragma unroll
        for (int cc = 0; cc < 4; ++cc) { czf[cc] = zf[cc];
#pragma unroll
            for (int ks = 0; ks < 4; ++ks) cpf[cc][ks] = pf[cc][ks]; }
        if (hh < 3) { const bf16* pvn = pv0 + (size_t)(hh + 1) * 64 * 128;
#pragma unroll
            for (int cc = 0; cc < 4; ++cc) { zf[cc] = *(const v2u*)(zrow + (hh + 1) * 64 + cc * 16);
#pragma unroll
                for (int ks = 0; ks < 4; ++ks) pf[cc][ks] = glbfrag(pvn + (size_t)cc * 16 * 128 + ks * 32); } }
        const float al = acs[hh * 128 + li];
        f32x4 yv[4];
#pragma unroll
        for (int cc = 0; cc < 4; ++cc) yv[cc] = (f32x4){0.f, 0.f, 0.f, 0.f};
#pragma unroll
        for (int ks = 0; ks < 4; ++ks)
#pragma unroll
            for (int cc = 0; cc < 4; ++cc) yv[cc] = mfma16(cpf[cc][ks], cf[ks], yv[cc]);
        { const float ea = exp_(al);
#pragma unroll
          for (int cc = 0; cc < 4; ++cc) yv[cc] = yv[cc] * ea; }
#pragma unroll
        for (int n = 0; n < 8; ++n) { const int s0 = n * 16 + 4 * q; const f32x4 as4 = *(const LAS f32x4*)(acs + hh * 128 + s0), ds4 = *(const LAS f32x4*)(dts + hh * 128 + s0);
            float v[4];
#pragma unroll
            for (int jj = 0; jj < 4; ++jj) v[jj] = (s0 + jj <= li) ? cb[n][jj] * exp_(fminf(al - as4[jj], 0.f)) * ds4[jj] : 0.f;
            v2u sw; sw.x = pk2(v[0], v[1]); sw.y = pk2(v[2], v[3]); *(LAS v2u*)(Sw + r * 136 + s0) = sw; }
        asm volatile("" ::: "memory");
        const LAS unsigned char* XIh = XI + (hh >> 1) * 32768;
#pragma unroll
        for (int ks = 0; ks < 4; ++ks) { const bf16x8 sa = ldsfrag(Sw + r * 136 + ks * 32 + q * 8);
#pragma unroll
            for (int cc = 0; cc < 4; ++cc) yv[cc] = mfma16(trfrag(XIh, I.lane, (hh & 1) * 4 + cc, ks), sa, yv[cc]); }
        asm volatile("" ::: "memory");
        const float dsk = hh == 0 ? dsk0 : hh == 1 ? dsk1 : hh == 2 ? dsk2 : dsk3;
#pragma unroll
        for (int cc = 0; cc < 4; ++cc) { const int pc = (hh & 1) * 64 + cc * 16 + 4 * q;
            const v2u xw = *(const LAS v2u*)(XIh + imgb_off(li, pc >> 3) + (pc & 7) * 2);
            const float xs[4] = {bflo(xw.x), bfhi(xw.x), bflo(xw.y), bfhi(xw.y)}, zz[4] = {bflo(czf[cc].x), bfhi(czf[cc].x), bflo(czf[cc].y), bfhi(czf[cc].y)};
            float yo[4];
#pragma unroll
            for (int jj = 0; jj < 4; ++jj) { yo[jj] = (yv[cc][jj] + xs[jj] * dsk) * zz[jj];     ssq += yo[jj] * yo[jj]; }
            v2u yw; yw.x = pk2(yo[0], yo[1]); yw.y = pk2(yo[2], yo[3]); *(v2u*)(yrow + hh * 64 + cc * 16) = yw; }
    }
    ssq += __shfl_xor(ssq, 16); ssq += __shfl_xor(ssq, 32);
    const float rs = rsq_(ssq * (1.0f / 256.0f) + EPS);
    asm volatile("s_waitcnt vmcnt(0)" ::: "memory");
    const float* ngp = P.ssm_norm + (size_t)l * 512 + g * 256 + 4 * q;
#pragma unroll
    for (int k = 0; k < 16; ++k) { const v2u yw = *(const v2u*)(yrow + k * 16); const f32x4 ng = *(const f32x4*)(ngp + k * 16);
        v2u o; o.x = pk2(bflo(yw.x) * rs * ng.x, bfhi(yw.x) * rs * ng.y); o.y = pk2(bflo(yw.y) * rs * ng.z, bfhi(yw.y) * rs * ng.w); *(v2u*)(yrow + k * 16) = o; }
}

struct Args { const float* in[31]; float* out; unsigned char* ws; };
__global__ void __launch_bounds__(NWAVES * 64, 2) mk_fwd(Args args) {
    extern __shared__ __attribute__((aligned(16))) unsigned char lds[];
    Frame F;
    F.lds = (LAS unsigned char*)lds;
    F.MISC = (volatile LAS unsigned*)(F.lds + MISC_OFF);
    F.G = gridDim.x; F.wave0 = __builtin_amdgcn_readfirstlane((int)(threadIdx.x >> 6));
    F.ctl = (gu32*)(args.ws + WS_CTL);
    for (int u = threadIdx.x; u < (LDS_BYTES - LDSCTL_OFF) / 4; u += NWAVES * 64) ((LAS unsigned*)(F.lds + LDSCTL_OFF))[u] = 0u;
    __syncthreads();
    if (threadIdx.x == 0) {
        LAS unsigned long long* tb = (LAS unsigned long long*)(F.lds + PTR_OFF);
#pragma unroll
        for (int i = 0; i < 31; ++i) tb[i] = (unsigned long long)args.in[i];
        tb[31] = (unsigned long long)args.out; tb[32] = (unsigned long long)args.ws;
    }
    __syncthreads();
    (void)xcd_barrier_post((unsigned*)(F.ctl + CW_BAR), F.MISC + 8);
#define GRID_BAR() do { XcdBarrier bb_; unsigned long long bp_ = (unsigned long long)(F.ctl + CW_BAR); asm volatile("" : "+s"(bp_)); bb_.bar = (unsigned*)(GAS unsigned*)bp_; bb_.x = xb_xcc_id(); bb_.st = F.MISC + 8; bb_.w0 = F.wave0; xcd_barrier(bb_); } while (0)

    const int NCV = (F.G >= 64 && F.G % 32 == 0) ? 64 * (F.G / 256 > 0 ? F.G / 256 : 1) : 0;
    { const Ids I0 = fresh_ids(F); convert_range(F, 0, NCV ? 2 * IT_FFN : IT_ALL, fresh_bid() * NWAVES + I0.wave, F.G * NWAVES); }
    prologue_small(F);
    { const Ptrs P = load_ptrs(F); row_phase<RP_FIRST>(F, P.x, P.H, P.SS, nullptr, nullptr, nullptr, nullptr); }
    GRID_BAR();
    {
        unsigned* cb_ = (unsigned*)(GAS unsigned*)(unsigned long long)(F.ctl + CW_BAR); bool even = (F.G % 8 == 0);
#pragma unroll
        for (int j = 0; j < 16; ++j) even = even && (xb_ld(&cb_[XB_XCNT(j)]) == (j < 8 ? (unsigned)F.G / 8u : 0u));
        const int rank = (int)F.MISC[10], xcc = (int)xb_xcc_id();
        F.vb = __builtin_amdgcn_readfirstlane(even ? rank * 8 + xcc : (int)blockIdx.x);
    }

#define FILL_ROWSCALE(ssp, S) \
    LAS float* rt_ = (LAS float*)(F.lds + RING_OFF + pg8::STAGE_BYTES);     \
    pg8::Unit u0_; u0_.pm = 0; u0_.pn = 0; (void)S.next(0, u0_); \
    { const Ids I_ = fresh_ids(F); __syncthreads(); if (I_.tid < 256) rt_[I_.tid] = rsq_((float)(ssp)[(size_t)u0_.pm * 256 + I_.tid] * (1.0f / (2048.0f * 1048576.0f)) + EPS); __syncthreads(); } \
    const pg8::RowScale R_{ssp, rt_, u0_.pm};
#pragma unroll 1
    for (int it = 0; it < 3 * NL; ++it) {
        const int l = it / 3, kind = it - 3 * l, f = kind >> 1;
        if (kind != 1) {
            const Ptrs P = load_ptrs(F);
            const int Gg = (it == 0) ? F.G - NCV : F.G;
            if (fresh_vb(F) >= Gg) { const Ids I0 = fresh_ids(F); convert_range(F, 2 * IT_FFN, IT_ALL, (fresh_vb(F) - Gg) * NWAVES + I0.wave, NCV * NWAVES); }
            else {
            pg8::Gemm g{P.H, P.Wgu + (size_t)(l * 2 + f) * (2 * FF) * D, M, 2 * FF, D}; pg8::StaticOrder S; S.init(M, 2 * FF, Gg, fresh_vb(F));
            const unsigned long long* ssp = P.SS + (size_t)it * M;
            FILL_ROWSCALE(ssp, S)
            pg8::EpiSwiGLU E{P.ACT, FF, R_};
            pg8::gemm_phase<pg8::EpiSwiGLU, pg8::StaticOrder, true, true>(F.lds + RING_OFF, g, S, E, F.wave0);
            }
            GRID_BAR();
        } else {
            {
                const Ptrs P = load_ptrs(F);
                row_phase<RP_DT>(F, nullptr, P.H, nullptr, nullptr, nullptr, P.WDT + (size_t)l * 16384, P.DT);
                pg8::Gemm g{P.H, P.Win + (size_t)l * PN * D, M, PN, D}; pg8::StaticOrder S; S.init(M, PN, F.G, fresh_vb(F));
                const unsigned long long* ssp = P.SS + (size_t)it * M;
                FILL_ROWSCALE(ssp, S)
                pg8::EpiBf16Rs E{P.PROJ, PN, R_};
                pg8::gemm_phase<pg8::EpiBf16Rs, pg8::StaticOrder, true, true>(F.lds + RING_OFF, g, S, E, F.wave0);
                GRID_BAR();
            }
            for (int u = fresh_bid(); u < 256; u += F.G) ssdA_unit(F, l, u);
            for (int u = fresh_bid(); u < 512; u += F.G) conv_unit<0>(F, l, u);
            for (int u = fresh_bid(); u < 256; u += F.G) sgu_unit(F, l, u);
            for (int u = fresh_bid(); u < 256; u += F.G) pool_unit(F, l, u);
            GRID_BAR();
            ssd_scan(F);
            GRID_BAR();
            for (int u = fresh_bid(); u < 256; u += F.G) ssdC_unit(F, l, u);
            GRID_BAR();
        }
        {
            const Ptrs P = load_ptrs(F);
            const bf16* A = kind != 1 ? P.ACT : P.Y; const bf16* Bt = kind != 1 ? P.Wd + (size_t)(l * 2 + f) * D * FF : P.Wout + (size_t)l * D * D;
            pg8::Gemm g{A, Bt, M, D, kind != 1 ? FF : D}; pg8::StaticOrder S; S.init(M, D, F.G, fresh_vb(F), 4);
            pg8::EpiResAdd E{P.H, D, kind != 1 ? 0.5f : 1.0f, it + 1 < 3 * NL ? P.SS + (size_t)(it + 1) * M : nullptr};
            pg8::gemm_phase<pg8::EpiResAdd, pg8::StaticOrder, true, true>(F.lds + RING_OFF, g, S, E, F.wave0);
            GRID_BAR();
        }
    }
#undef FILL_ROWSCALE
    { const Ptrs P = load_ptrs(F); row_phase<RP_FINAL>(F, nullptr, P.H, nullptr, P.final_norm, P.X, nullptr, nullptr); }
}

extern "C" void kernel_launch(void* const* d_in, const int* in_sizes, int n_in, void* d_out, int out_size, void* d_ws, size_t ws_size, hipStream_t stream) {
    static int grid = 0;
    if (grid == 0) {
        if (n_in != 31 || in_sizes[0] != M * D || out_size != M * D || ws_size < WS_END) { fprintf(stderr, "kernel_launch: unexpected shapes (n_in %d, in0 %d, out %d, ws %zu < %zu); nothing launched\n", n_in, n_in > 0 ? in_sizes[0] : -1, out_size, ws_size, (size_t)WS_END); grid = -1; return; }
        int dev = 0, cus = 0, per_cu = 0;
        if (hipGetDevice(&dev) != hipSuccess || hipDeviceGetAttribute(&cus, hipDeviceAttributeMultiprocessorCount, dev) != hipSuccess) { fprintf(stderr, "kernel_launch: device query failed\n"); grid = -1; return; }
        if (hipFuncSetAttribute((const void*)mk_fwd, hipFuncAttributeMaxDynamicSharedMemorySize, LDS_BYTES) != hipSuccess) { fprintf(stderr, "kernel_launch: hipFuncSetAttribute failed\n"); grid = -1; return; }
        if (hipOccupancyMaxActiveBlocksPerMultiprocessor(&per_cu, (const void*)mk_fwd, NWAVES * 64, LDS_BYTES) != hipSuccess || per_cu < 1) { fprintf(stderr, "kernel_launch: occupancy query reports %d blocks per CU\n", per_cu); }
        (void)hipGetLastError();
        grid = cus;
    }
    if (grid < 0) return;
    if (hipMemsetAsync((char*)d_ws + WS_CTL, 0, CTL_ZERO_BYTES, stream) != hipSuccess) { fprintf(stderr, "kernel_launch: memset failed\n"); return; }
    Args a{};
    for (int i = 0; i < 31; ++i) a.in[i] = (const float*)d_in[i];
    a.out = (float*)d_out; a.ws = (unsigned char*)d_ws;
    hipLaunchKernelGGL(mk_fwd, dim3(grid), dim3(NWAVES * 64), LDS_BYTES, stream, a);
    const hipError_t le = hipPeekAtLastError();
    if (le != hipSuccess) fprintf(stderr, "kernel_launch: launch failed: %s\n", hipGetErrorName(le));
}
```

Baseline: 9.971 ms.

## Overhaul weight prologue, add MFMA dt projection, skip causal SSD blocks, fuse accumulator zeroing

This bundles several unrelated changes. The pipelined fp32-to-bf16 weight conversion, which overlapped with the first FFN GEMM, is replaced by a simpler standalone prologue_weights pass. The dt projection moves from a row_phase to an MFMA-based dt_phase that uses a bf16 weight copy and applies the row scale afterwards. In the SSD intra-chunk kernel, upper-triangular blocks that causality makes zero are skipped, with waves reassigned to balance the triangle. The GEMM now starts from a zero-C MFMA on the first k-step instead of clearing accumulators, the row-scale LDS fill is folded into the GEMM prologue, and the projection epilogue is templated per activation mode. The simpler prologue gives up the previous overlap with compute, and the many changes together raise correctness risk.

```diff
diff --git a/kernel.hip b/kernel.hip
--- a/kernel.hip
+++ b/kernel.hip
@@ -50,7 +50,7 @@
     }
 };
 struct EpiSwiGLU {
-    static constexpr bool PERM = true, AFTER_DRAIN = false;
+    static constexpr bool PERM = true, AFTER_DRAIN = false, ZERO_C = true;
     bf16_t* O; int ldc; RowScale R;
     __device__ __forceinline__ void operator()(const f32x4 (&acc)[2][2][4][2], const Unit& u, int wr, int wc, int fr, int fq) const {
         const int row0 = u.pm * BM + wr * 64 + fr, col0 = u.pn * HALF + wc * 32 + 8 * fq;
@@ -75,34 +75,45 @@
     }
 };
 struct EpiBf16Rs {
-    static constexpr bool PERM = true, AFTER_DRAIN = false;
+    static constexpr bool PERM = true, AFTER_DRAIN = false, ZERO_C = true;
     bf16_t* O; int ldc; RowScale R;
+    template <int MODE> __device__ __forceinline__ void body(const f32x4 (&acc)[2][2][4][2], const float (&rs)[2][4], bf16_t* O0, const float ca, const float cb) const {
+#pragma unroll
+        for (int ai = 0; ai < 2; ++ai)
+#pragma unroll
+            for (int m = 0; m < 4; ++m) { bf16_t* rowp = O0 + (size_t)(ai * HALF + m * 16) * ldc; const float r = rs[ai][m];
+#pragma unroll
+                for (int bj = 0; bj < 2; ++bj) { unsigned wv[4];
+                    f32x2 x[4], y[4], e[4];
+#pragma unroll
+                    for (int p = 0; p < 4; ++p) { x[p] = (f32x2){acc[ai][bj][m][p >> 1][2 * (p & 1)], acc[ai][bj][m][p >> 1][2 * (p & 1) + 1]}; x[p] = x[p] * r; }
+                    if (MODE != 0) {
+#pragma unroll
+                        for (int p = 0; p < 4; ++p) y[p] = MODE == 1 ? x[p] * -1.44269504089f : x[p] * ((x[p] * x[p]) * cb + ca) * -1.44269504089f;
+#pragma unroll
+                        for (int p = 0; p < 4; ++p) e[p] = (f32x2){__builtin_amdgcn_exp2f(y[p].x), __builtin_amdgcn_exp2f(y[p].y)};
+#pragma unroll
+                        for (int p = 0; p < 4; ++p) e[p] = e[p] + 1.0f;
+#pragma unroll
+                        for (int p = 0; p < 4; ++p) e[p] = (f32x2){__builtin_amdgcn_rcpf(e[p].x), __builtin_amdgcn_rcpf(e[p].y)};
+#pragma unroll
+                        for (int p = 0; p < 4; ++p) x[p] = MODE == 1 ? e[p] : x[p] * e[p]; }
+#pragma unroll
+                    for (int p = 0; p < 4; ++p) wv[p] = pkbf(x[p]);
+                    u32x4 w; w.x = wv[0]; w.y = wv[1]; w.z = wv[2]; w.w = wv[3];
+                    *(u32x4*)(rowp + bj * HALF) = w; } }
+    }
     __device__ __forceinline__ void operator()(const f32x4 (&acc)[2][2][4][2], const Unit& u, int wr, int wc, int fr, int fq) const {
         const int row0 = u.pm * BM + wr * 64 + fr, col0 = u.pn * BM + wc * 32 + 8 * fq;
         float rs[2][4]; R.load(rs, u, wr, fr);
-        const int mode = (u.pn == 4 || u.pn == 5) ? 1 : (u.pn >= 6 && u.pn <= 9) ? 3 : (u.pn == 10 || u.pn == 11) ? 2 : 0;
-        const float ca = mode == 3 ? 1.5957691216f : 1.0f, cb = mode == 3 ? 0.0713548163f : 0.0f;
-#pragma unroll
-        for (int ai = 0; ai < 2; ++ai)
-#pragma unroll
-            for (int m = 0; m < 4; ++m) { bf16_t* rowp = O + (size_t)(row0 + ai * HALF + m * 16) * ldc + col0; const float r = rs[ai][m];
-#pragma unroll
-                for (int bj = 0; bj < 2; ++bj) { unsigned wv[4];
-#pragma unroll
-                    for (int n = 0; n < 2; ++n)
-#pragma unroll
-                        for (int jp = 0; jp < 2; ++jp) { f32x2 x = {acc[ai][bj][m][n][2 * jp], acc[ai][bj][m][n][2 * jp + 1]}; x = x * r;
-                            if (mode != 0) { const f32x2 y = x * ((x * x) * cb + ca) * -1.44269504089f;
-                                f32x2 e = {__builtin_amdgcn_exp2f(y.x), __builtin_amdgcn_exp2f(y.y)}; e = e + 1.0f;
-                                const f32x2 sg = {__builtin_amdgcn_rcpf(e.x), __builtin_amdgcn_rcpf(e.y)};
-                                x = mode == 1 ? sg : x * sg; }
-                            wv[2 * n + jp] = pkbf(x); }
-                    u32x4 w; w.x = wv[0]; w.y = wv[1]; w.z = wv[2]; w.w = wv[3];
-                    *(u32x4*)(rowp + bj * HALF) = w; } }
+        bf16_t* O0 = O + (size_t)row0 * ldc + col0;
+        if (u.pn == 4 || u.pn == 5) body<1>(acc, rs, O0, 1.0f, 0.0f);
+        else if (u.pn >= 6 && u.pn <= 11) { const bool ge = u.pn <= 9; body<2>(acc, rs, O0, ge ? 1.5957691216f : 1.0f, ge ? 0.0713548163f : 0.0f); }
+        else body<0>(acc, rs, O0, 1.0f, 0.0f);
     }
 };
 struct EpiResAdd {
-    static constexpr bool PERM = true, AFTER_DRAIN = false;
+    static constexpr bool PERM = true, AFTER_DRAIN = false, ZERO_C = false;
     bf16_t* XB; int ldc; float s; unsigned long long* SS;
     __device__ __forceinline__ void operator()(const f32x4 (&acc)[2][2][4][2], const Unit& u, int wr, int wc, int fr, int fq) const {
         const int row0 = u.pm * BM + wr * 64 + fr, col0 = u.pn * BM + wc * 32 + 8 * fq;
@@ -131,8 +142,11 @@
     }
 };
 
-template <class Epi, class Sched, bool ALIGN_EPI = false, bool SP2 = false>
-__device__ __forceinline__ void gemm_phase(PG8_LAS unsigned char* lds_in, const Gemm g, const Sched& S, const Epi& E, const int wave0) {
+struct NoPre { __device__ __forceinline__ void operator()(int) const {} };
+struct FillRow { const unsigned long long* SS; PG8_LAS float* rt; int pm;
+    __device__ __forceinline__ void operator()(int tid) const { if (tid < 256) rt[tid] = __builtin_amdgcn_rsqf((float)SS[(size_t)pm * 256 + tid] * (1.0f / (2048.0f * 1048576.0f)) + 1e-6f); } };
+template <class Epi, class Sched, bool ALIGN_EPI = false, bool SP2 = false, class Pre = NoPre>
+__device__ __forceinline__ void gemm_phase(PG8_LAS unsigned char* lds_in, const Gemm g, const Sched& S, const Epi& E, const int wave0, const Pre pre = Pre()) {
     PG8_LAS unsigned char* lds = lds_in; asm volatile("" : "+s"(lds));
     int wid_ = wave0; asm volatile("" : "+s"(wid_));
     unsigned msk_ = ~0u; asm volatile("" : "+s"(msk_));
@@ -155,6 +169,9 @@
 #define PG8_LDB(dst, b, h) do { _Pragma("unroll") for (int n = 0; n < 2; ++n) _Pragma("unroll") for (int k = 0; k < 2; ++k) dst[n][k] = *(const PG8_LAS bf16x8*)(lds + PG8_SB(b, h) + boff + n * 2048 + k * 1024); } while (0)
 #define PG8_MMA(ai, bj, At, Bt) do { __builtin_amdgcn_s_setprio(1); _Pragma("unroll") for (int m = 0; m < 4; ++m) _Pragma("unroll") for (int n = 0; n < 2; ++n) _Pragma("unroll") for (int k = 0; k < 2; ++k) \
         acc[ai][bj][m][n] = __builtin_amdgcn_mfma_f32_16x16x32_bf16(Bt[n][k], At[m][k], acc[ai][bj][m][n], 0, 0, 0); __builtin_amdgcn_s_setprio(0); } while (0)
+#define PG8_MMA0(ai, bj, At, Bt) do { __builtin_amdgcn_s_setprio(1); _Pragma("unroll") for (int m = 0; m < 4; ++m) _Pragma("unroll") for (int n = 0; n < 2; ++n) { \
+        acc[ai][bj][m][n] = __builtin_amdgcn_mfma_f32_16x16x32_bf16(Bt[n][0], At[m][0], (f32x4){0.f, 0.f, 0.f, 0.f}, 0, 0, 0); \
+        acc[ai][bj][m][n] = __builtin_amdgcn_mfma_f32_16x16x32_bf16(Bt[n][1], At[m][1], acc[ai][bj][m][n], 0, 0, 0); } __builtin_amdgcn_s_setprio(0); } while (0)
 #define PG8_WAIT_V(n) asm volatile("s_waitcnt vmcnt(" #n ")" ::: "memory")
 #define PG8_WAIT_L(n) asm volatile("s_waitcnt lgkmcnt(" #n ")" ::: "memory")
 #define PG8_BAR __builtin_amdgcn_s_barrier()
@@ -162,6 +179,7 @@
     Unit cur, nxt; int ui = 0;
     if (!S.next(0, cur)) return;
     f32x4 acc[2][2][4][2];
+    if constexpr (!(SP2 && Epi::ZERO_C)) {
 #pragma unroll
     for (int a = 0; a < 2; ++a)
 #pragma unroll
@@ -170,11 +188,13 @@
             for (int m = 0; m < 4; ++m)
 #pragma unroll
                 for (int n = 0; n < 2; ++n) acc[a][b][m][n] = (f32x4){0.f, 0.f, 0.f, 0.f};
+    }
     bf16x8 At[4][2], B0[2][2], B1[2][2];
     const char* cA = (const char*)g.A + (size_t)cur.pm * tstep; const char* cB = (const char*)g.Bt + (size_t)cur.pn * tstep;
     S.a_ready(cur);
     if constexpr (SP2) {
         PG8_STAGE(PG8_SB(0, 0), cB, voffB); PG8_STAGE(PG8_SB(0, 1), cB + hstep, voffB); PG8_STAGE(PG8_SA(0, 0), cA, voffA); PG8_STAGE(PG8_SA(0, 1), cA + hstep, voffA);
+        pre(tid);
         if (wr == 1) PG8_BAR;
         PG8_WAIT_V(2); PG8_BAR;
         PG8_STAGE(PG8_SB(1, 0), cB + kstep, voffB); PG8_STAGE(PG8_SA(1, 0), cA + kstep, voffA); PG8_STAGE(PG8_SB(1, 1), cB + hstep + kstep, voffB);
@@ -197,9 +217,9 @@
             if (last && has_next) S.a_ready(nxt);
             if constexpr (SP2) {
             PG8_LDB(B0, 0, 0); PG8_LDB(B1, 0, 1); PG8_SCHED; PG8_LDA(At, 0, 0); PG8_STAGE(PG8_SA(1, 1), a1 + hstep, voffA);
-            PG8_WAIT_V(8); PG8_WAIT_L(0); PG8_BAR; PG8_MMA(0, 0, At, B0); PG8_MMA(0, 1, At, B1); PG8_BAR; PG8_SCHED;
+            PG8_WAIT_V(8); PG8_WAIT_L(0); PG8_BAR; if (Epi::ZERO_C && t == 0) { PG8_MMA0(0, 0, At, B0); PG8_MMA0(0, 1, At, B1); } else { PG8_MMA(0, 0, At, B0); PG8_MMA(0, 1, At, B1); } PG8_BAR; PG8_SCHED;
             PG8_LDA(At, 0, 1); PG8_STAGE(PG8_SB(0, 0), b2, voffB); PG8_STAGE(PG8_SB(0, 1), b2 + hstep, voffB); PG8_STAGE(PG8_SA(0, 0), a2, voffA);
-            PG8_WAIT_V(8); PG8_WAIT_L(0); PG8_BAR; PG8_MMA(1, 0, At, B0); PG8_MMA(1, 1, At, B1); PG8_BAR; PG8_SCHED;
+            PG8_WAIT_V(8); PG8_WAIT_L(0); PG8_BAR; if (Epi::ZERO_C && t == 0) { PG8_MMA0(1, 0, At, B0); PG8_MMA0(1, 1, At, B1); } else { PG8_MMA(1, 0, At, B0); PG8_MMA(1, 1, At, B1); } PG8_BAR; PG8_SCHED;
             PG8_LDB(B0, 1, 0); PG8_LDB(B1, 1, 1); PG8_SCHED; PG8_LDA(At, 1, 0); PG8_STAGE(PG8_SA(0, 1), a2 + hstep, voffA);
             PG8_WAIT_V(8); PG8_WAIT_L(0); PG8_BAR; PG8_MMA(0, 0, At, B0); PG8_MMA(0, 1, At, B1); PG8_BAR; PG8_SCHED;
             PG8_LDA(At, 1, 1); PG8_STAGE(PG8_SB(1, 0), b3, voffB); PG8_STAGE(PG8_SB(1, 1), b3 + hstep, voffB); PG8_STAGE(PG8_SA(1, 0), a3, voffA);
@@ -226,6 +246,7 @@
         if constexpr (ALIGN_EPI) { if (wr == 0) PG8_BAR; }
         if constexpr (!Epi::AFTER_DRAIN) { E(acc, cur, wr, wc, fr, fq); S.done(cur); }
         if (!has_next) break;
+        if constexpr (!(SP2 && Epi::ZERO_C)) {
 #pragma unroll
         for (int a = 0; a < 2; ++a)
 #pragma unroll
@@ -234,6 +255,7 @@
                 for (int m = 0; m < 4; ++m)
 #pragma unroll
                     for (int n = 0; n < 2; ++n) acc[a][b][m][n] = (f32x4){0.f, 0.f, 0.f, 0.f};
+        }
         cur = nxt; cA = nA; cB = nB; ++ui;
         if constexpr (ALIGN_EPI) { if (wr == 1) PG8_BAR; }
     }
@@ -247,6 +269,7 @@
 #undef PG8_LDA
 #undef PG8_LDB
 #undef PG8_MMA
+#undef PG8_MMA0
 #undef PG8_WAIT_V
 #undef PG8_WAIT_L
 #undef PG8_BAR
@@ -448,7 +471,7 @@
         *sln_g, *sln_b, *sgu_ws, *sgu_b, *ssm_cw, *ssm_cb, *ssm_dtb, *ssm_alog, *ssm_d, *ssm_norm, *w_out, *final_norm;
     float* X;
     bf16 *Wgu, *Wd, *Win, *Wout, *PoolW, *PwT, *WsM, *H, *ACT, *PROJ, *Y, *PREV;
-    float *DT, *STATES, *CD, *ACS, *WDT;
+    float *DT, *STATES, *CD, *ACS; bf16* WDB;
     unsigned long long* SS;
     bf16* XBC;
 };
@@ -476,74 +499,45 @@
     P.Wgu = (bf16*)(ws + WS_WGU); P.Wd = (bf16*)(ws + WS_WD); P.Win = (bf16*)(ws + WS_WIN); P.Wout = (bf16*)(ws + WS_WOUT);
     P.PoolW = (bf16*)(ws + WS_POOLW); P.PwT = (bf16*)(ws + WS_PWT); P.WsM = (bf16*)(ws + WS_WSM);
     P.H = (bf16*)(ws + WS_H); P.ACT = (bf16*)(ws + WS_ACT); P.PROJ = (bf16*)(ws + WS_PROJ); P.Y = (bf16*)(ws + WS_Y); P.PREV = (bf16*)(ws + WS_PREV);
-    P.DT = (float*)(ws + WS_DT); P.STATES = (float*)(ws + WS_STATES); P.CD = (float*)(ws + WS_CD); P.ACS = (float*)(ws + WS_ACS); P.WDT = (float*)(ws + WS_WDT); P.SS = (unsigned long long*)(ws + WS_SS); P.XBC = (bf16*)(ws + WS_XBC);
+    P.DT = (float*)(ws + WS_DT); P.STATES = (float*)(ws + WS_STATES); P.CD = (float*)(ws + WS_CD); P.ACS = (float*)(ws + WS_ACS); P.WDB = (bf16*)(ws + WS_WDT); P.SS = (unsigned long long*)(ws + WS_SS); P.XBC = (bf16*)(ws + WS_XBC);
     return P;
 }
 constexpr int IT_FFN = (D / 64) * (FF / 32);
 constexpr int IT_WIN = (D / 64) * (PN / 32), IT_WOUT = (D / 64) * (D / 32);
 constexpr int IT_PW = (512 / 64) * (512 / 32);
 constexpr int IT_LAYER = 6 * IT_FFN + IT_WIN + IT_WOUT + IT_PW, IT_ALL = NL * IT_LAYER;
-#define TI_DECODE(it_, W_, WT_, KS_, ldw_, KD_, dr_, k0_, n0_) do { \
-        const int l_ = (it_) / IT_LAYER; int r_ = (it_) % IT_LAYER; \
-        if (r_ < 6 * IT_FFN) { \
-            const int f_ = r_ / (3 * IT_FFN); r_ -= f_ * 3 * IT_FFN; const int which_ = r_ / IT_FFN; r_ -= which_ * IT_FFN; \
-            if (which_ < 2) {     \
-                const int nblk_ = FF / 32, kb_ = r_ / nblk_, nb_ = r_ % nblk_, nn_ = 32 * nb_; \
-                W_ = (which_ == 0 ? (f_ ? P.ffn_wg[1] : P.ffn_wg[0]) : (f_ ? P.ffn_wu[1] : P.ffn_wu[0])) + (size_t)l_ * D * FF; \
-                WT_ = P.Wgu + (size_t)(l_ * 2 + f_) * (2 * FF) * D; KS_ = (f_ ? P.ffn_norm[1] : P.ffn_norm[0]) + (size_t)l_ * D; \
-                ldw_ = FF; KD_ = D; dr_ = (nn_ >> 7) * 256 + (which_ ? 128 : 0) + (nn_ & 127); k0_ = 64 * kb_; n0_ = nn_; \
-            } else {              \
-                const int nblk_ = D / 32, kb_ = r_ / nblk_, nb_ = r_ % nblk_; \
-                W_ = (f_ ? P.ffn_wd[1] : P.ffn_wd[0]) + (size_t)l_ * FF * D; WT_ = P.Wd + (size_t)(l_ * 2 + f_) * D * FF; KS_ = nullptr; \
-                ldw_ = D; KD_ = FF; dr_ = 32 * nb_; k0_ = 64 * kb_; n0_ = 32 * nb_; } \
-        } else { r_ -= 6 * IT_FFN; \
-            if (r_ < IT_WIN) { const int nblk_ = PN / 32, kb_ = r_ / nblk_, nb_ = r_ % nblk_;     \
-                W_ = P.w_in + (size_t)l_ * D * INC; WT_ = P.Win + (size_t)l_ * PN * D; KS_ = P.mix_norm + (size_t)l_ * D; ldw_ = INC; KD_ = D; dr_ = 32 * nb_; k0_ = 64 * kb_; n0_ = 32 * nb_; \
-            } else if (r_ < IT_WIN + IT_WOUT) { r_ -= IT_WIN; const int nblk_ = D / 32, kb_ = r_ / nblk_, nb_ = r_ % nblk_; \
-                W_ = P.w_out + (size_t)l_ * D * D; WT_ = P.Wout + (size_t)l_ * D * D; KS_ = nullptr; ldw_ = D; KD_ = D; dr_ = 32 * nb_; k0_ = 64 * kb_; n0_ = 32 * nb_; \
-            } else { r_ -= IT_WIN + IT_WOUT; const int nblk_ = 512 / 32, kb_ = r_ / nblk_, nb_ = r_ % nblk_;         \
-                W_ = P.cpw_w + (size_t)l_ * 512 * 512; WT_ = P.PwT + (size_t)l_ * 512 * 512; KS_ = nullptr; ldw_ = 512; KD_ = 512; dr_ = 32 * nb_; k0_ = 64 * kb_; n0_ = 32 * nb_; } } } while (0)
-#define TI_LOAD(v_, g0_, g1_, W_, KS_, ldw_, k0_, n0_) do { const float* wp_ = W_ + (size_t)(k0_ + (I.lane >> 3)) * ldw_ + n0_ + 4 * (I.lane & 7); \
-        _Pragma("unroll") for (int i_ = 0; i_ < 8; ++i_) v_[i_] = *(const f32x4*)(wp_ + (size_t)(8 * i_) * ldw_); \
-        g0_ = (f32x4){1.f, 1.f, 1.f, 1.f}; g1_ = g0_; if (KS_) { g0_ = *(const f32x4*)(KS_ + k0_ + 8 * (I.lane & 7)); g1_ = *(const f32x4*)(KS_ + k0_ + 8 * (I.lane & 7) + 4); } } while (0)
-__device__ __forceinline__ void convert_range(Frame& F, const int ib, const int ie, const int gw, const int NGW) {
-    __syncthreads();
+__device__ __forceinline__ void prologue_weights(Frame& F) {
     const Ptrs P = load_ptrs(F); const Ids I = fresh_ids(F);
     LAS unsigned char* const L = fresh_lds(F.lds);
     LAS float* scr = (LAS float*)(L + RING_OFF + I.wave * 16384);
-    const float* tW = nullptr; const float* tKS = nullptr; int tldw = 0, tn0 = 0;
-    bf16* cWT = nullptr; int cKD = 0, cdr = 0, ck0 = 0; f32x4 v[8]; f32x4 g0 = {1.f, 1.f, 1.f, 1.f}, g1 = g0;
-    bf16* aWT = nullptr; int aKD = 0, adr = 0, ak0 = 0; f32x4 va[8]; f32x4 ga0 = g0, ga1 = g0;
-#pragma unroll
-    for (int i = 0; i < 8; ++i) { v[i] = (f32x4){0.f, 0.f, 0.f, 0.f}; va[i] = v[i]; }
-    int it = ib + gw;
-    if (it < ie) { TI_DECODE(it, tW, cWT, tKS, tldw, cKD, cdr, ck0, tn0); TI_LOAD(v, g0, g1, tW, tKS, tldw, ck0, tn0); }
-    if (it + NGW < ie) { TI_DECODE(it + NGW, tW, aWT, tKS, tldw, aKD, adr, ak0, tn0); TI_LOAD(va, ga0, ga1, tW, tKS, tldw, ak0, tn0); }
-#pragma unroll 1
-    while (it < ie) {
-        const int nx2 = it + 2 * NGW;
-        bf16* bWT = nullptr; int bKD = 0, bdr = 0, bk0 = 0; f32x4 vb[8]; f32x4 gb0 = {1.f, 1.f, 1.f, 1.f}, gb1 = gb0;
-#pragma unroll
-        for (int i = 0; i < 8; ++i) vb[i] = (f32x4){0.f, 0.f, 0.f, 0.f};
-        if (nx2 < ie) { TI_DECODE(nx2, tW, bWT, tKS, tldw, bKD, bdr, bk0, tn0); TI_LOAD(vb, gb0, gb1, tW, tKS, tldw, bk0, tn0); }
-#pragma unroll
-        for (int i = 0; i < 8; ++i) { LAS float* wq = scr + (8 * i + (I.lane >> 3)) * 33 + 4 * (I.lane & 7); wq[0] = v[i].x; wq[1] = v[i].y; wq[2] = v[i].z; wq[3] = v[i].w; }
-        LDS_WAIT(); asm volatile("" ::: "memory");
-        { const int c = I.lane & 7;
-#pragma unroll
-          for (int j = 0; j < 4; ++j) { const int n = (I.lane >> 3) + 8 * j; const LAS float* sp = scr + (8 * c) * 33 + n;
-              v4u o; o.x = pk2(sp[0 * 33] * g0.x, sp[1 * 33] * g0.y); o.y = pk2(sp[2 * 33] * g0.z, sp[3 * 33] * g0.w); o.z = pk2(sp[4 * 33] * g1.x, sp[5 * 33] * g1.y); o.w = pk2(sp[6 * 33] * g1.z, sp[7 * 33] * g1.w);
-              *(GAS v4u*)(cWT + (size_t)(cdr + n) * cKD + ck0 + 8 * c) = o; } }
-        LDS_WAIT(); asm volatile("" ::: "memory");
-#pragma unroll
-        for (int i = 0; i < 8; ++i) { v[i] = va[i]; va[i] = vb[i]; }
-        g0 = ga0; g1 = ga1; cWT = aWT; cKD = aKD; cdr = adr; ck0 = ak0;
-        ga0 = gb0; ga1 = gb1; aWT = bWT; aKD = bKD; adr = bdr; ak0 = bk0; it += NGW;
-    }
-    __syncthreads();
-}
-__device__ __forceinline__ void prologue_small(Frame& F) {
-    const Ptrs P = load_ptrs(F); const Ids I = fresh_ids(F);
+    const int gw = fresh_bid() * NWAVES + I.wave, NGW = F.G * NWAVES;
+    for (int it = gw; it < IT_ALL; it += NGW) {
+        const int l = it / IT_LAYER; int r = it % IT_LAYER;
+        if (r < 6 * IT_FFN) {
+            const int f = r / (3 * IT_FFN); r -= f * 3 * IT_FFN; const int which = r / IT_FFN; r -= which * IT_FFN;
+            if (which < 2) {
+                const int nblk = FF / 32, kb = r / nblk, nb = r % nblk, n0 = 32 * nb;
+                const float* W = (which == 0 ? (f ? P.ffn_wg[1] : P.ffn_wg[0]) : (f ? P.ffn_wu[1] : P.ffn_wu[0])) + (size_t)l * D * FF;
+                bf16* WT = P.Wgu + (size_t)(l * 2 + f) * (2 * FF) * D;
+                const int drow0 = (n0 >> 7) * 256 + (which ? 128 : 0) + (n0 & 127);
+                transpose_item(W, FF, D, WT, drow0, 64 * kb, n0, scr, I.lane, (f ? P.ffn_norm[1] : P.ffn_norm[0]) + (size_t)l * D);
+            } else {
+                const int nblk = D / 32, kb = r / nblk, nb = r % nblk;
+                const float* W = (f ? P.ffn_wd[1] : P.ffn_wd[0]) + (size_t)l * FF * D;
+                bf16* WT = P.Wd + (size_t)(l * 2 + f) * D * FF;
+                transpose_item(W, D, FF, WT, 32 * nb, 64 * kb, 32 * nb, scr, I.lane, nullptr);
+            }
+        } else {
+            r -= 6 * IT_FFN;
+            if (r < IT_WIN) { const int nblk = PN / 32, kb = r / nblk, nb = r % nblk;
+                transpose_item(P.w_in + (size_t)l * D * INC, INC, D, P.Win + (size_t)l * PN * D, 32 * nb, 64 * kb, 32 * nb, scr, I.lane, P.mix_norm + (size_t)l * D);
+            } else if (r < IT_WIN + IT_WOUT) { r -= IT_WIN; const int nblk = D / 32, kb = r / nblk, nb = r % nblk;
+                transpose_item(P.w_out + (size_t)l * D * D, D, D, P.Wout + (size_t)l * D * D, 32 * nb, 64 * kb, 32 * nb, scr, I.lane, nullptr);
+            } else { r -= IT_WIN + IT_WOUT; const int nblk = 512 / 32, kb = r / nblk, nb = r % nblk;
+                transpose_item(P.cpw_w + (size_t)l * 512 * 512, 512, 512, P.PwT + (size_t)l * 512 * 512, 32 * nb, 64 * kb, 32 * nb, scr, I.lane, nullptr);
+            }
+        }
+    }
     const int gt = fresh_bid() * (NWAVES * 64) + I.tid, NGT = F.G * NWAVES * 64;
     for (int i = gt; i < NL * 4 * 128 * 128; i += NGT) {
         const int c = i & 127, d = (i >> 7) & 127, lg = i >> 14;
@@ -551,9 +545,11 @@
         P.WsM[i] = (bf16)f2bf(c <= d ? P.sgu_ws[i] : 0.0f);
     }
     for (int i = gt; i < (3 * NL - 1) * M; i += NGT) P.SS[M + i] = 0ull;
-    for (int i = gt; i < NL * 16384; i += NGT) {
-        const int l = i >> 14, rem = i & 16383, k = rem >> 3, j8 = rem & 7, ln = (k >> 2) & 63, j = k >> 8, ii = k & 3, slot = (j * 4 + ii) * 64 + ln;
-        P.WDT[(size_t)l * 16384 + (j8 >> 2) * 8192 + slot * 4 + (j8 & 3)] = P.mix_norm[(size_t)l * D + k] * P.w_in[((size_t)l * D + k) * INC + PN + j8];
+    for (int i = gt; i < NL * 32768; i += NGT) {
+        const int l = i >> 15, rem = i & 32767, ks = rem >> 9, r = (rem >> 5) & 15, k = ks * 32 + (rem & 31);
+        const float w = P.mix_norm[(size_t)l * D + k] * P.w_in[((size_t)l * D + k) * INC + PN + (r & 7)];
+        const unsigned hi = f2bf(w);
+        P.WDB[i] = (bf16)(r < 8 ? hi : f2bf(w - bf2f((bf16)hi)));
     }
 }
 
@@ -598,6 +594,30 @@
             ss = wave_sum(ss);
             if (I.lane == 0) SS0[m] = (unsigned long long)(ss * 1048576.0f + 0.5f);
         }
+    } else if (MODE == RP_FINAL) {
+#pragma unroll 1
+        for (int mb = gw; mb < M; mb += 4 * NGW) {
+            v2u xc[4][8];
+#pragma unroll
+            for (int r = 0; r < 4; ++r) { const int m = mb + r * NGW;
+#pragma unroll
+                for (int j = 0; j < 8; ++j) xc[r][j] = (v2u){0u, 0u};
+                if (m < M) { const v2u* xr = (const v2u*)(XB + (size_t)m * D) + I.lane;
+#pragma unroll
+                    for (int j = 0; j < 8; ++j) xc[r][j] = xr[64 * j]; } }
+            float ss[4];
+#pragma unroll
+            for (int r = 0; r < 4; ++r) { ss[r] = 0.f;
+#pragma unroll
+                for (int j = 0; j < 8; ++j) { const float a = bflo(xc[r][j].x), b = bfhi(xc[r][j].x), c = bflo(xc[r][j].y), d = bfhi(xc[r][j].y); ss[r] += (a * a + b * b) + (c * c + d * d); } }
+            wave_sum4(ss);
+#pragma unroll
+            for (int r = 0; r < 4; ++r) { const int m = mb + r * NGW;
+                const float rstd = 1.0f / sqrtf(ss[r] * (1.0f / D) + EPS);
+                if (m < M) { f32x4* o = (f32x4*)(outf + (size_t)m * D) + I.lane;
+#pragma unroll
+                    for (int j = 0; j < 8; ++j) { const f32x4 v = {bflo(xc[r][j].x), bfhi(xc[r][j].x), bflo(xc[r][j].y), bfhi(xc[r][j].y)}; o[64 * j] = v * rstd * g[j]; } } }
+        }
     } else {
         v2u nx[8];
         if (gw < M) { const v2u* xr = (const v2u*)(XB + (size_t)gw * D) + I.lane;
@@ -626,6 +646,39 @@
 #pragma unroll
                 for (int j = 0; j < 8; ++j) o[64 * j] = v[j] * rstd * g[j]; }
         }
+    }
+}
+
+__device__ __forceinline__ void dt_phase(Frame& F, int l, const unsigned long long* ssp) {
+    __syncthreads();
+    const Ptrs P = load_ptrs(F); const Ids I = fresh_ids(F); LAS unsigned char* const L = fresh_lds(F.lds);
+    LAS bf16* TB = (LAS bf16*)(L + RING_OFF);
+    LAS float* CB = (LAS float*)(L + RING_OFF + 65536);
+    {   v4u tb[8]; const v4u* src = (const v4u*)(P.WDB + (size_t)l * 32768);
+#pragma unroll
+        for (int i = 0; i < 8; ++i) tb[i] = src[I.tid + 512 * i];
+#pragma unroll
+        for (int i = 0; i < 8; ++i) ((LAS v4u*)TB)[I.tid + 512 * i] = tb[i]; }
+    __syncthreads();
+    const int r = I.lane & 15, q = I.lane >> 4, t = I.wave >> 1, h = I.wave & 1;
+#pragma unroll 1
+    for (int rb = fresh_bid() * 64; rb < M; rb += F.G * 64) {
+        const int row = rb + 16 * t + r;
+        const bf16* xp = P.H + (size_t)row * D + 1024 * h + 8 * q;
+        f32x4 acc = {0.f, 0.f, 0.f, 0.f};
+#pragma unroll
+        for (int bt = 0; bt < 2; ++bt) { bf16x8 xf[16];
+#pragma unroll
+            for (int sx = 0; sx < 16; ++sx) xf[sx] = glbfrag(xp + (bt * 16 + sx) * 32);
+#pragma unroll
+            for (int sx = 0; sx < 16; ++sx) { const int ks = 32 * h + 16 * bt + sx; acc = mfma16(ldsfrag(TB + (ks * 16 + r) * 32 + 8 * q), xf[sx], acc); } }
+        if (h == 1) *(LAS f32x4*)(CB + (t * 64 + I.lane) * 4) = acc;
+        __syncthreads();
+        if (h == 0) { const f32x4 o = *(const LAS f32x4*)(CB + (t * 64 + I.lane) * 4); acc = acc + o;
+            f32x4 lo; lo.x = __shfl_xor(acc.x, 32); lo.y = __shfl_xor(acc.y, 32); lo.z = __shfl_xor(acc.z, 32); lo.w = __shfl_xor(acc.w, 32);
+            const float rstd = 1.0f / sqrtf((float)ssp[row] * (1.0f / (2048.0f * 1048576.0f)) + EPS);
+            if (q < 2) *(f32x4*)(P.DT + (size_t)row * 8 + 4 * q) = (acc + lo) * rstd; }
+        __syncthreads();
     }
 }
 
@@ -952,14 +1005,15 @@
             else { const int j = it - (i < 12 ? 4096 : 6144), li = j >> 4, cg = j & 15; *(LAS v4u*)((i < 12 ? BM : CM) + li * 136 + cg * 8) = w[i]; } }
     }
     __syncthreads();
-    const int r = I.lane & 15, q = I.lane >> 4, l0 = I.wave * 16, li = l0 + r;
+    const int grp = I.wave < 4 ? I.wave : 11 - I.wave;
+    const int r = I.lane & 15, q = I.lane >> 4, l0 = grp * 16, li = l0 + r;
     bf16x8 cf[4]; f32x4 cb[8];
 #pragma unroll
     for (int n = 0; n < 8; ++n) cb[n] = (f32x4){0.f, 0.f, 0.f, 0.f};
 #pragma unroll
     for (int ks = 0; ks < 4; ++ks) { cf[ks] = ldsfrag(CM + li * 136 + ks * 32 + q * 8);
 #pragma unroll
-        for (int n = 0; n < 8; ++n) cb[n] = mfma16(ldsfrag(BM + (n * 16 + r) * 136 + ks * 32 + q * 8), cf[ks], cb[n]); }
+        for (int n = 0; n < 8; ++n) if (n <= grp) cb[n] = mfma16(ldsfrag(BM + (n * 16 + r) * 136 + ks * 32 + q * 8), cf[ks], cb[n]); }
     __syncthreads();
     LAS bf16* Sw = BM + l0 * 136;
     float ssq = 0.f;
@@ -995,15 +1049,17 @@
 #pragma unroll
           for (int cc = 0; cc < 4; ++cc) yv[cc] = yv[cc] * ea; }
 #pragma unroll
-        for (int n = 0; n < 8; ++n) { const int s0 = n * 16 + 4 * q; const f32x4 as4 = *(const LAS f32x4*)(acs + hh * 128 + s0), ds4 = *(const LAS f32x4*)(dts + hh * 128 + s0);
-            float v[4];
-#pragma unroll
-            for (int jj = 0; jj < 4; ++jj) v[jj] = (s0 + jj <= li) ? cb[n][jj] * exp_(fminf(al - as4[jj], 0.f)) * ds4[jj] : 0.f;
-            v2u sw; sw.x = pk2(v[0], v[1]); sw.y = pk2(v[2], v[3]); *(LAS v2u*)(Sw + r * 136 + s0) = sw; }
+        for (int n = 0; n < 8; ++n) { const int s0 = n * 16 + 4 * q;
+            if (n <= grp) { const f32x4 as4 = *(const LAS f32x4*)(acs + hh * 128 + s0), ds4 = *(const LAS f32x4*)(dts + hh * 128 + s0);
+                float v[4];
+#pragma unroll
+                for (int jj = 0; jj < 4; ++jj) v[jj] = (s0 + jj <= li) ? cb[n][jj] * exp_(fminf(al - as4[jj], 0.f)) * ds4[jj] : 0.f;
+                v2u sw; sw.x = pk2(v[0], v[1]); sw.y = pk2(v[2], v[3]); *(LAS v2u*)(Sw + r * 136 + s0) = sw; }
+            else if (n == grp + 1 && (n & 1)) *(LAS v2u*)(Sw + r * 136 + s0) = (v2u){0u, 0u}; }
         asm volatile("" ::: "memory");
         const LAS unsigned char* XIh = XI + (hh >> 1) * 32768;
 #pragma unroll
-        for (int ks = 0; ks < 4; ++ks) { const bf16x8 sa = ldsfrag(Sw + r * 136 + ks * 32 + q * 8);
+        for (int ks = 0; ks < 4; ++ks) if (2 * ks <= grp) { const bf16x8 sa = ldsfrag(Sw + r * 136 + ks * 32 + q * 8);
 #pragma unroll
             for (int cc = 0; cc < 4; ++cc) yv[cc] = mfma16(trfrag(XIh, I.lane, (hh & 1) * 4 + cc, ks), sa, yv[cc]); }
         asm volatile("" ::: "memory");
@@ -1046,9 +1102,7 @@
     (void)xcd_barrier_post((unsigned*)(F.ctl + CW_BAR), F.MISC + 8);
 #define GRID_BAR() do { XcdBarrier bb_; unsigned long long bp_ = (unsigned long long)(F.ctl + CW_BAR); asm volatile("" : "+s"(bp_)); bb_.bar = (unsigned*)(GAS unsigned*)bp_; bb_.x = xb_xcc_id(); bb_.st = F.MISC + 8; bb_.w0 = F.wave0; xcd_barrier(bb_); } while (0)
 
-    const int NCV = (F.G >= 64 && F.G % 32 == 0) ? 64 * (F.G / 256 > 0 ? F.G / 256 : 1) : 0;
-    { const Ids I0 = fresh_ids(F); convert_range(F, 0, NCV ? 2 * IT_FFN : IT_ALL, fresh_bid() * NWAVES + I0.wave, F.G * NWAVES); }
-    prologue_small(F);
+    prologue_weights(F);
     { const Ptrs P = load_ptrs(F); row_phase<RP_FIRST>(F, P.x, P.H, P.SS, nullptr, nullptr, nullptr, nullptr); }
     GRID_BAR();
     {
@@ -1062,32 +1116,28 @@
 #define FILL_ROWSCALE(ssp, S) \
     LAS float* rt_ = (LAS float*)(F.lds + RING_OFF + pg8::STAGE_BYTES);     \
     pg8::Unit u0_; u0_.pm = 0; u0_.pn = 0; (void)S.next(0, u0_); \
-    { const Ids I_ = fresh_ids(F); __syncthreads(); if (I_.tid < 256) rt_[I_.tid] = rsq_((float)(ssp)[(size_t)u0_.pm * 256 + I_.tid] * (1.0f / (2048.0f * 1048576.0f)) + EPS); __syncthreads(); } \
+    const pg8::FillRow PF_{ssp, rt_, u0_.pm};     \
     const pg8::RowScale R_{ssp, rt_, u0_.pm};
 #pragma unroll 1
     for (int it = 0; it < 3 * NL; ++it) {
         const int l = it / 3, kind = it - 3 * l, f = kind >> 1;
         if (kind != 1) {
             const Ptrs P = load_ptrs(F);
-            const int Gg = (it == 0) ? F.G - NCV : F.G;
-            if (fresh_vb(F) >= Gg) { const Ids I0 = fresh_ids(F); convert_range(F, 2 * IT_FFN, IT_ALL, (fresh_vb(F) - Gg) * NWAVES + I0.wave, NCV * NWAVES); }
-            else {
-            pg8::Gemm g{P.H, P.Wgu + (size_t)(l * 2 + f) * (2 * FF) * D, M, 2 * FF, D}; pg8::StaticOrder S; S.init(M, 2 * FF, Gg, fresh_vb(F));
+            pg8::Gemm g{P.H, P.Wgu + (size_t)(l * 2 + f) * (2 * FF) * D, M, 2 * FF, D}; pg8::StaticOrder S; S.init(M, 2 * FF, F.G, fresh_vb(F));
             const unsigned long long* ssp = P.SS + (size_t)it * M;
             FILL_ROWSCALE(ssp, S)
             pg8::EpiSwiGLU E{P.ACT, FF, R_};
-            pg8::gemm_phase<pg8::EpiSwiGLU, pg8::StaticOrder, true, true>(F.lds + RING_OFF, g, S, E, F.wave0);
-            }
+            pg8::gemm_phase<pg8::EpiSwiGLU, pg8::StaticOrder, true, true, pg8::FillRow>(F.lds + RING_OFF, g, S, E, F.wave0, PF_);
             GRID_BAR();
         } else {
             {
                 const Ptrs P = load_ptrs(F);
-                row_phase<RP_DT>(F, nullptr, P.H, nullptr, nullptr, nullptr, P.WDT + (size_t)l * 16384, P.DT);
+                dt_phase(F, l, P.SS + (size_t)it * M);
                 pg8::Gemm g{P.H, P.Win + (size_t)l * PN * D, M, PN, D}; pg8::StaticOrder S; S.init(M, PN, F.G, fresh_vb(F));
                 const unsigned long long* ssp = P.SS + (size_t)it * M;
                 FILL_ROWSCALE(ssp, S)
                 pg8::EpiBf16Rs E{P.PROJ, PN, R_};
-                pg8::gemm_phase<pg8::EpiBf16Rs, pg8::StaticOrder, true, true>(F.lds + RING_OFF, g, S, E, F.wave0);
+                pg8::gemm_phase<pg8::EpiBf16Rs, pg8::StaticOrder, true, true, pg8::FillRow>(F.lds + RING_OFF, g, S, E, F.wave0, PF_);
                 GRID_BAR();
             }
             for (int u = fresh_bid(); u < 256; u += F.G) ssdA_unit(F, l, u);
```

Measured after the change: 9.889 ms (median of 2 runs). About the same (-0.8%).
